# Optimization experiments

Measured on AMD Instinct MI355X. Metric: run time of the kernel, lower is better.

Reference implementation:

```python
"""Hybrid decoder block: parallel multi-scale causal pooling mixer and native sparse attention (NSA),
merged by per-channel sigmoid gates (Griffin-style), followed by one output projection.

Inputs: x (BATCH, SEQ, D_MODEL) float32 plus per-layer parameters stacked over DEPTH.
Output: (BATCH, SEQ, D_MODEL) = final RMSNorm of the residual stream.
"""
import jax, jax.numpy as jnp
from jax import lax
import numpy as np

D_MODEL = 2048
BATCH = 1
SEQ = 8192
DEPTH = 1

POOL_WIDTH = D_MODEL // 2
POOL_WINDOWS = (2, 4, 8, 16)
N_POOL_GROUPS = len(POOL_WINDOWS)
POOL_GROUP = POOL_WIDTH // N_POOL_GROUPS
N_Q_HEADS = 16
N_KV_HEADS = 4
GROUP = N_Q_HEADS // N_KV_HEADS
HEAD_DIM = D_MODEL // N_Q_HEADS
NSA_WIDTH = N_Q_HEADS * HEAD_DIM
KV_WIDTH = N_KV_HEADS * HEAD_DIM
CMP_BLOCK = 32
CMP_STRIDE = 16
CMP_HIDDEN = 2 * HEAD_DIM
SEL_BLOCK = 64
N_SEL = 16
WINDOW = 512
Q_BLOCK = 128
ROPE_THETA = 10000.0
EPS = 1e-6
NEG = -1e30
FORCE = 1e6
N_BRANCHES = 2
IN_SPLITS = (POOL_WIDTH, POOL_WIDTH, NSA_WIDTH, KV_WIDTH, KV_WIDTH, KV_WIDTH, KV_WIDTH,
             KV_WIDTH, KV_WIDTH, NSA_WIDTH, 3 * N_Q_HEADS)
D_IN = sum(IN_SPLITS)


def rmsnorm(x, w):
    xf = x.astype(jnp.float32)
    y = xf * lax.rsqrt(jnp.mean(xf * xf, axis=-1, keepdims=True) + EPS)
    return (y * w.astype(jnp.float32)).astype(x.dtype)


def rope(x, pos):
    half = HEAD_DIM // 2
    inv = ROPE_THETA ** (-jnp.arange(half, dtype=jnp.float32) / half)
    ang = pos.astype(jnp.float32)[:, None] * inv[None, :]
    cos = jnp.cos(ang)[None, :, None, :]
    sin = jnp.sin(ang)[None, :, None, :]
    xf = x.astype(jnp.float32)
    x1, x2 = xf[..., :half], xf[..., half:]
    return jnp.concatenate([x1 * cos - x2 * sin, x2 * cos + x1 * sin], axis=-1).astype(x.dtype)


def pool_mixer(u, mix, scale):
    b, s, _ = u.shape
    ug = u.reshape(b, s, N_POOL_GROUPS, POOL_GROUP)
    uf = ug.astype(jnp.float32)
    c = jnp.pad(jnp.cumsum(uf, axis=1), ((0, 0), (1, 0), (0, 0), (0, 0)))
    t = np.arange(s)
    win = np.array(POOL_WINDOWS)
    lo = np.maximum(t[:, None] + 1 - win[None, :], 0)
    cnt = jnp.asarray(np.minimum(t[:, None] + 1, win[None, :]).astype(np.float32))
    c_lo = c[:, lo, np.arange(N_POOL_GROUPS)[None, :]]
    mean = (c[:, 1:] - c_lo) / cnt[None, :, :, None]
    pooled = (mean - uf).astype(u.dtype)
    z = jnp.einsum("bsgc,gcd->bsgd", pooled, mix).reshape(b, s, POOL_WIDTH)
    return z * scale


def compress(kraw, pe, w1, w2):
    s = kraw.shape[1]
    n_cmp = (s - CMP_BLOCK) // CMP_STRIDE + 1
    idx = np.arange(n_cmp)[:, None] * CMP_STRIDE + np.arange(CMP_BLOCK)[None, :]
    kb = kraw[:, idx] + pe[None, None, :, None, :]
    hdn = jax.nn.silu(jnp.einsum("bnlhd,ldf->bnhf", kb, w1))
    return jnp.einsum("bnhf,fe->bnhe", hdn, w2)


def nsa_attention(q, kc, vc, ks, vs, kw, vw, gates):
    b, s = q.shape[0], q.shape[1]
    n_cmp = kc.shape[1]
    n_blk = s // SEL_BLOCK
    n_sel = min(N_SEL, n_blk)
    scale = HEAD_DIM ** -0.5
    cmp_end = jnp.arange(n_cmp) * CMP_STRIDE + CMP_BLOCK - 1
    ratio = SEL_BLOCK // CMP_STRIDE
    sub = CMP_BLOCK // CMP_STRIDE
    sel_idx = (np.arange(n_blk)[:, None, None] * ratio + np.arange(ratio)[None, :, None]
               - np.arange(sub)[None, None, :]).reshape(n_blk, ratio * sub)
    sel_valid = jnp.asarray((sel_idx >= 0) & (sel_idx < n_cmp))
    sel_idx = np.clip(sel_idx, 0, n_cmp - 1)
    ks_blk = ks.reshape(b, n_blk, SEL_BLOCK, N_KV_HEADS, HEAD_DIM).transpose(0, 3, 1, 2, 4)
    vs_blk = vs.reshape(b, n_blk, SEL_BLOCK, N_KV_HEADS, HEAD_DIM).transpose(0, 3, 1, 2, 4)
    kw_pad = jnp.pad(kw, ((0, 0), (WINDOW, 0), (0, 0), (0, 0)))
    vw_pad = jnp.pad(vw, ((0, 0), (WINDOW, 0), (0, 0), (0, 0)))
    gather = jax.vmap(jax.vmap(lambda kt, ix: kt[ix]))
    jblk = jnp.arange(n_blk)

    def block(i):
        s0 = i * Q_BLOCK
        qb = lax.dynamic_slice_in_dim(q, s0, Q_BLOCK, axis=1)
        gb = lax.dynamic_slice_in_dim(gates, s0, Q_BLOCK, axis=1)
        tpos = s0 + jnp.arange(Q_BLOCK)
        sc = jnp.einsum("bqhgd,bnhd->bhgqn", qb, kc, preferred_element_type=jnp.float32) * scale
        cvalid = cmp_end[None, :] <= tpos[:, None]
        p_c = jnp.where(cvalid, jax.nn.softmax(jnp.where(cvalid, sc, NEG), axis=-1), 0.0)
        o_c = jnp.einsum("bhgqn,bnhe->bqhge", p_c.astype(vc.dtype), vc)
        imp_c = p_c.sum(axis=2)
        imp = jnp.where(sel_valid, imp_c[..., sel_idx], 0.0).sum(-1)
        jt = (tpos // SEL_BLOCK)[:, None]
        forced = (jblk[None, :] == 0) | (jblk[None, :] == jt) | (jblk[None, :] == jt - 1)
        imp = jnp.where(forced, FORCE, imp)
        imp = jnp.where(jblk[None, :] > jt, NEG, imp)
        _, top = lax.top_k(imp, n_sel)
        kg = gather(ks_blk, top)
        vg = gather(vs_blk, top)
        kpos = top[..., None] * SEL_BLOCK + jnp.arange(SEL_BLOCK)
        svalid = kpos <= tpos[None, None, :, None, None]
        ss = jnp.einsum("bqhgd,bhqnld->bhgqnl", qb, kg, preferred_element_type=jnp.float32) * scale
        ss = jnp.where(svalid[:, :, None], ss, NEG)
        p_s = jax.nn.softmax(ss.reshape(ss.shape[:4] + (-1,)), axis=-1).reshape(ss.shape)
        o_s = jnp.einsum("bhgqnl,bhqnle->bqhge", p_s.astype(vg.dtype), vg)
        kwb = lax.dynamic_slice_in_dim(kw_pad, s0, WINDOW + Q_BLOCK, axis=1)
        vwb = lax.dynamic_slice_in_dim(vw_pad, s0, WINDOW + Q_BLOCK, axis=1)
        wpos = s0 - WINDOW + jnp.arange(WINDOW + Q_BLOCK)
        diff = tpos[:, None] - wpos[None, :]
        wvalid = (diff >= 0) & (diff < WINDOW) & (wpos[None, :] >= 0)
        sw = jnp.einsum("bqhgd,bkhd->bhgqk", qb, kwb, preferred_element_type=jnp.float32) * scale
        p_w = jax.nn.softmax(jnp.where(wvalid, sw, NEG), axis=-1)
        o_w = jnp.einsum("bhgqk,bkhe->bqhge", p_w.astype(vwb.dtype), vwb)
        return gb[..., 0:1] * o_c + gb[..., 1:2] * o_s + gb[..., 2:3] * o_w

    out = lax.map(block, jnp.arange(s // Q_BLOCK))
    return out.transpose(1, 0, 2, 3, 4, 5).reshape(b, s, NSA_WIDTH)


def setup_inputs(seed: int = 0) -> dict:
    key = jax.random.key(seed)
    ks = jax.random.split(key, 20)
    f32 = jnp.float32
    nrm = lambda k, shape, fan: jax.random.normal(k, shape, f32) * (fan ** -0.5)
    L = DEPTH
    return {
        "x": jax.random.normal(ks[0], (BATCH, SEQ, D_MODEL), f32),
        "norm_w": 1.0 + 0.05 * jax.random.normal(ks[1], (L, D_MODEL), f32),
        "w_in": nrm(ks[2], (L, D_MODEL, D_IN), D_MODEL),
        "pool_mix": nrm(ks[3], (L, N_POOL_GROUPS, POOL_GROUP, POOL_GROUP), POOL_GROUP),
        "pool_scale": 1.0 + 0.1 * jax.random.normal(ks[4], (L, POOL_WIDTH), f32),
        "cmp_pe_k": 0.1 * jax.random.normal(ks[5], (L, CMP_BLOCK, HEAD_DIM), f32),
        "cmp_w1_k": nrm(ks[6], (L, CMP_BLOCK, HEAD_DIM, CMP_HIDDEN), CMP_BLOCK * HEAD_DIM),
        "cmp_w2_k": nrm(ks[7], (L, CMP_HIDDEN, HEAD_DIM), CMP_HIDDEN),
        "cmp_pe_v": 0.1 * jax.random.normal(ks[8], (L, CMP_BLOCK, HEAD_DIM), f32),
        "cmp_w1_v": nrm(ks[9], (L, CMP_BLOCK, HEAD_DIM, CMP_HIDDEN), CMP_BLOCK * HEAD_DIM),
        "cmp_w2_v": nrm(ks[10], (L, CMP_HIDDEN, HEAD_DIM), CMP_HIDDEN),
        "w_pool_out": nrm(ks[11], (L, POOL_WIDTH, D_MODEL), POOL_WIDTH),
        "w_nsa_out": nrm(ks[12], (L, NSA_WIDTH, D_MODEL), NSA_WIDTH),
        "w_merge": nrm(ks[13], (L, D_MODEL, N_BRANCHES * D_MODEL), D_MODEL),
        "b_merge": 0.01 * jax.random.normal(ks[14], (L, N_BRANCHES * D_MODEL), f32),
        "w_out": nrm(ks[15], (L, D_MODEL, D_MODEL), D_MODEL),
        "final_norm_w": 1.0 + 0.05 * jax.random.normal(ks[16], (D_MODEL,), f32),
    }


def reference(x, norm_w, w_in, pool_mix, pool_scale, cmp_pe_k, cmp_w1_k, cmp_w2_k,
              cmp_pe_v, cmp_w1_v, cmp_w2_v, w_pool_out, w_nsa_out, w_merge, b_merge,
              w_out, final_norm_w):
    b, s, _ = x.shape
    pos = jnp.arange(s)
    n_cmp = (s - CMP_BLOCK) // CMP_STRIDE + 1
    cmp_pos = jnp.arange(n_cmp) * CMP_STRIDE + CMP_BLOCK - 1
    split_at = np.cumsum(IN_SPLITS)[:-1].tolist()
    for layer in range(DEPTH):
        h = rmsnorm(x, norm_w[layer])
        proj = h @ w_in[layer]
        (u_pool, g_pool, q, kc_raw, vc_raw, k_sel, v_sel, k_win, v_win,
         g_nsa, g_br) = jnp.split(proj, split_at, axis=-1)
        y_pool = pool_mixer(u_pool, pool_mix[layer], pool_scale[layer]) * jax.nn.silu(g_pool)
        y_a = y_pool @ w_pool_out[layer]
        heads = lambda t, n: t.reshape(b, s, n, HEAD_DIM)
        qh = rope(heads(q, N_Q_HEADS), pos).reshape(b, s, N_KV_HEADS, GROUP, HEAD_DIM)
        kc = rope(compress(heads(kc_raw, N_KV_HEADS), cmp_pe_k[layer], cmp_w1_k[layer],
                           cmp_w2_k[layer]), cmp_pos)
        vc = compress(heads(vc_raw, N_KV_HEADS), cmp_pe_v[layer], cmp_w1_v[layer], cmp_w2_v[layer])
        ksh = rope(heads(k_sel, N_KV_HEADS), pos)
        kwh = rope(heads(k_win, N_KV_HEADS), pos)
        gates = jax.nn.sigmoid(g_br).reshape(b, s, N_KV_HEADS, GROUP, 3)
        o_nsa = nsa_attention(qh, kc, vc, ksh, heads(v_sel, N_KV_HEADS), kwh,
                              heads(v_win, N_KV_HEADS), gates)
        y_b = (o_nsa * jax.nn.silu(g_nsa)) @ w_nsa_out[layer]
        gm = jax.nn.sigmoid(h @ w_merge[layer] + b_merge[layer]).reshape(b, s, N_BRANCHES, D_MODEL)
        merged = gm[:, :, 0] * y_a + gm[:, :, 1] * y_b
        x = x + merged @ w_out[layer]
    return rmsnorm(x, final_norm_w)
```

## Files before the change

kernel.hip:

```cpp
#include <hip/hip_runtime.h>
#include <cstdio>
#include <cstdint>

#define LAS __attribute__((address_space(3)))
#define GAS __attribute__((address_space(1)))
typedef unsigned short bf16_t;
typedef short bf16x8 __attribute__((ext_vector_type(8)));
typedef short s16x4 __attribute__((ext_vector_type(4)));
typedef float f32x4 __attribute__((ext_vector_type(4)));
typedef float f32x16 __attribute__((ext_vector_type(16)));
typedef unsigned u32x4 __attribute__((ext_vector_type(4)));
typedef unsigned u32x2 __attribute__((ext_vector_type(2)));
typedef float f32x2_t __attribute__((ext_vector_type(2)));
typedef __bf16 bf16x2_t __attribute__((ext_vector_type(2)));

#ifndef EXP_QKT2
#define EXP_QKT2 0
#endif
#ifndef DUP_PHASE
#define DUP_PHASE -1
#endif
#ifndef N_LAUNCHES_PER_PHASE
#define N_LAUNCHES_PER_PHASE 0
#endif

constexpr int S = 8192, DM = 2048, NCAT = 13568;
constexpr int HD = 128, NKV = 4, NCMP = 511;
constexpr float EPS = 1e-6f;

constexpr size_t MiB = 1u << 20;
constexpr size_t WS_CTL = 0, CTL_BYTES = 1 * MiB;
constexpr size_t WS_WCAT = 1 * MiB;
constexpr size_t WS_SLAB = WS_WCAT;
constexpr size_t WS_ONSA = WS_WCAT;
constexpr size_t WS_MIXT = 54 * MiB;
constexpr size_t WS_WPOT = 55 * MiB;
constexpr size_t WS_WNOT = 59 * MiB;
constexpr size_t WS_WOT  = 67 * MiB;
constexpr size_t WS_W1KT = 75 * MiB, WS_W1VT = 77 * MiB;
constexpr size_t WS_W2KT = 79 * MiB, WS_W2VT = 79 * MiB + 65536;
constexpr size_t WS_B1P  = 80 * MiB + 262144;
constexpr size_t WS_B1   = 79 * MiB + 131072 + 32768;
constexpr size_t WS_KC   = 79 * MiB + 262144, WS_VC = 79 * MiB + 786432;
constexpr size_t WS_ROPE = 81 * MiB;
constexpr size_t WS_SSQ  = 85 * MiB;
constexpr size_t WS_H    = 86 * MiB;
constexpr size_t WS_U    = 118 * MiB, WS_GP = 134 * MiB;
constexpr size_t WS_YAG  = WS_U;
constexpr size_t WS_Q    = 150 * MiB;
constexpr size_t WS_KCR  = 182 * MiB, WS_VCR = 190 * MiB, WS_KS = 198 * MiB, WS_VS = 206 * MiB, WS_KW = 214 * MiB, WS_VW = 222 * MiB;
constexpr size_t WS_GN   = 230 * MiB;
constexpr size_t WS_GBR  = 262 * MiB;
constexpr size_t WS_K8S = 198 * MiB, WS_K8W = 202 * MiB;
constexpr size_t WS_V8S = 206 * MiB, WS_V8W = 210 * MiB;
constexpr size_t WS_V8TS = 214 * MiB, WS_V8TW = 218 * MiB;
constexpr size_t WS_Q8   = 266 * MiB;
constexpr size_t WS_END  = 282 * MiB;
constexpr int CW_BAR = 4096;

constexpr int RING_BYTES = 131072;
constexpr int LDSCTL_OFF = RING_BYTES, MISC_OFF = LDSCTL_OFF + 320;
constexpr int LDS_BYTES = 147456;
constexpr int NWAVES = 8;

#define LDS_WAIT() asm volatile("s_waitcnt lgkmcnt(0)" ::: "memory")
#define VM_WAIT() asm volatile("s_waitcnt vmcnt(0)" ::: "memory")

__device__ __forceinline__ unsigned cvtpk(float lo, float hi) { f32x2_t v = {lo, hi}; bf16x2_t b = __builtin_convertvector(v, bf16x2_t); return __builtin_bit_cast(unsigned, b); }
__device__ __forceinline__ unsigned cvt4_fp8(float a, float b, float c, float d) { int w = __builtin_amdgcn_cvt_pk_fp8_f32(a, b, 0, false); return (unsigned)__builtin_amdgcn_cvt_pk_fp8_f32(c, d, w, true); }
__device__ __forceinline__ float bf2f(unsigned short h) { return __builtin_bit_cast(float, (unsigned)h << 16); }
__device__ __forceinline__ float bflo(unsigned w) { return __builtin_bit_cast(float, w << 16); }
__device__ __forceinline__ float bfhi(unsigned w) { return __builtin_bit_cast(float, w & 0xffff0000u); }
__device__ __forceinline__ float sigmoidf_(float x) { return __builtin_amdgcn_rcpf(1.0f + __expf(-x)); }
__device__ __forceinline__ float siluf_(float x) { return x * __builtin_amdgcn_rcpf(1.0f + __expf(-x)); }
__device__ __forceinline__ int otid() { int t = threadIdx.x; asm volatile("" : "+v"(t)); return t; }
__device__ __forceinline__ unsigned dpp_x1(unsigned v) { return __builtin_amdgcn_update_dpp(0u, v, 0xB1, 0xF, 0xF, false); }
__device__ __forceinline__ unsigned dpp_x2(unsigned v) { return __builtin_amdgcn_update_dpp(0u, v, 0x4E, 0xF, 0xF, false); }
__device__ __forceinline__ unsigned dpp_m8(unsigned v) { return __builtin_amdgcn_update_dpp(0u, v, 0x141, 0xF, 0xF, false); }
__device__ __forceinline__ float dpp_x1f(float v) { return __uint_as_float(dpp_x1(__float_as_uint(v))); }
__device__ __forceinline__ int crow(int r, int hi) { return (r & 3) + 8 * (r >> 2) + 4 * hi; }
__device__ __forceinline__ float wave_sum(float v) {
#pragma unroll
    for (int o = 1; o < 64; o <<= 1) v += __shfl_xor(v, o);
    return v;
}

#define XB_TMO      128
#define XB_XCNT(j)  (256  + 64 * (j))
#define XB_XSUB(j)  (1280 + 64 * (j))
#define XB_XGEN(j)  (2304 + 64 * (j))
#define XB_TOP      3328
#define XB_TOPGEN   3392
#define XCD_BAR_WORDS 3456
#define XB_SPIN_CAP (1u << 18)
__device__ __forceinline__ unsigned xb_ld(unsigned* p)              { return __hip_atomic_load(p, __ATOMIC_RELAXED, __HIP_MEMORY_SCOPE_AGENT); }
__device__ __forceinline__ unsigned xb_add(unsigned* p, unsigned v) { return __hip_atomic_fetch_add(p, v, __ATOMIC_RELAXED, __HIP_MEMORY_SCOPE_AGENT); }
__device__ __forceinline__ unsigned xb_xcc_id() { return (unsigned)__builtin_amdgcn_s_getreg((3 << 11) | 20) & 0xFu; }
#define XB_SPIN(cond, bar) do { unsigned _sp = 0; while (cond) { __builtin_amdgcn_s_sleep(1); \
    if ((++_sp & 255u) == 0u) { if (xb_ld(&(bar)[XB_TMO])) break; if (_sp > XB_SPIN_CAP) { atomicAdd(&(bar)[XB_TMO], 1u); break; } } } } while (0)
struct XcdBarrier { unsigned* bar; unsigned x; volatile LAS unsigned* st; };
__device__ __forceinline__ XcdBarrier xcd_barrier_post(unsigned* bar, volatile LAS unsigned* st) {
    XcdBarrier b; b.bar = bar; b.x = xb_xcc_id(); b.st = st;
    if (threadIdx.x == 0) (void)xb_add(&bar[XB_XCNT(b.x)], 1u);
    return b;
}
__device__ __forceinline__ void xcd_barrier_complete(unsigned* bar, unsigned x, unsigned& nloc, unsigned& nx) {
    const unsigned G = gridDim.x * gridDim.y * gridDim.z;
    unsigned sum, cnt, mine, sp = 0u;
    for (;;) {
        sum = 0u; cnt = 0u; mine = 0u;
#pragma unroll
        for (unsigned j = 0; j < 16; ++j) { const unsigned c = xb_ld(&bar[XB_XCNT(j)]); sum += c; cnt += (c > 0u) ? 1u : 0u; mine = (j == x) ? c : mine; }
        if (sum == G) break;
        __builtin_amdgcn_s_sleep(1);
        if ((++sp & 255u) == 0u) { if (xb_ld(&bar[XB_TMO])) break; if (sp > XB_SPIN_CAP) { atomicAdd(&bar[XB_TMO], 1u); break; } }
    }
    nloc = mine > 0u ? mine : 1u; nx = cnt > 0u ? cnt : 1u;
}
__device__ __forceinline__ void xcd_barrier(const XcdBarrier& b) {
    asm volatile("s_waitcnt vmcnt(0)" ::: "memory");
    __syncthreads();
    if (threadIdx.x == 0) {
        unsigned* bar = b.bar;
        __builtin_amdgcn_s_waitcnt(0);
        unsigned nloc = b.st[0], nx = b.st[1];
        if (nloc == 0u) { xcd_barrier_complete(bar, b.x, nloc, nx); b.st[0] = nloc; b.st[1] = nx; }
        const unsigned old = xb_add(&bar[XB_XSUB(b.x)], 1u);
        const unsigned gen = old / nloc;
        if (old + 1u == (gen + 1u) * nloc) {
            __builtin_amdgcn_fence(__ATOMIC_RELEASE, "agent");
            asm volatile("s_waitcnt vmcnt(0)" ::: "memory");
            const unsigned og = xb_add(&bar[XB_TOP], 1u);
            const unsigned tg = og / nx;
            if (og + 1u == (tg + 1u) * nx) xb_add(&bar[XB_TOPGEN], 1u);
            else XB_SPIN(xb_ld(&bar[XB_TOPGEN]) == tg, bar);
            __builtin_amdgcn_fence(__ATOMIC_ACQUIRE, "agent");
            xb_add(&bar[XB_XGEN(b.x)], 1u);
            asm volatile("s_waitcnt vmcnt(0)" ::: "memory");
        } else {
            XB_SPIN(xb_ld(&bar[XB_XGEN(b.x)]) == gen, bar);
            __builtin_amdgcn_fence(__ATOMIC_ACQUIRE, "agent");
            asm volatile("s_waitcnt vmcnt(0)" ::: "memory");
        }
    }
    __syncthreads();
}

namespace pg8 {
constexpr int BM = 256, BK = 64, HALF = 128, HTB = HALF * BK * 2, STAGE_BYTES = 8 * HTB, NXCD = 8, WGM = 8;
__host__ __device__ __forceinline__ int lds_byte(int r, int c) { const int st = (r >> 4) * 2 + (c >> 5), rr = r & 15, cc = c & 31, ob = rr * 64 + cc * 2; return st * 1024 + (ob ^ (((ob >> 9) & 1) << 5)); }
__host__ __device__ __forceinline__ void stage_rc(int b, int& R, int& C) { const int st = b / 1024, sb = b % 1024, swz = sb ^ (((sb >> 9) & 1) << 5); R = (st >> 1) * 16 + swz / 64; C = (st & 1) * 32 + (swz % 64) / 2; }
__host__ __device__ __forceinline__ int perm32(int rho) { const int n = rho >> 4, i = rho & 15; return 8 * (i >> 2) + 4 * n + (i & 3); }
struct Unit { int pm, pn; };
struct Gemm { const bf16_t* A; const bf16_t* Bt; int lda, ldb, K; };
struct AddrAffine { size_t tA, tB;
    __device__ __forceinline__ const char* A(const char* b, const Unit& u) const { return b + (size_t)u.pm * tA; }
    __device__ __forceinline__ const char* B(const char* b, const Unit& u) const { return b + (size_t)u.pn * tB; }
    __device__ __forceinline__ size_t ka(int t) const { return (size_t)t * (BK * 2); } };
struct AddrCmp { int ntile;
    __device__ __forceinline__ const char* A(const char* b, const Unit& u) const { return b + (size_t)(u.pm >> 3) * (8 * MiB) + (size_t)((u.pm >> 1) & 3) * (2 * MiB) + (size_t)(u.pm & 1) * (256 * 4096) + ka(u.pn * ntile); }
    __device__ __forceinline__ const char* B(const char* b, const Unit& u) const { return b + (size_t)(u.pm >> 3) * (2 * MiB) + (size_t)u.pn * ntile * (BK * 2); }
    __device__ __forceinline__ size_t ka(int t) const { return (size_t)t * (BK * 2); } };
struct StaticOrder {
    int nM, nN, nwg, G, c;
    __host__ __device__ void init(int M, int N, int G_, int c_) { nM = M / BM; nN = N / BM; nwg = nM * nN; G = G_; c = c_; }
    __host__ __device__ bool next(int i, Unit& u) const {
        const long L = (long)i * G + c; if (L >= nwg) return false;
        int wgid = (int)L; { const int q = nwg / NXCD, r = nwg % NXCD, xcd = wgid % NXCD, off = wgid / NXCD; wgid = (xcd < r ? xcd * (q + 1) : r * (q + 1) + (xcd - r) * q) + off; }
        const int nig = WGM * nN, gid = wgid / nig, fm = gid * WGM, gsz = (nM - fm) < WGM ? (nM - fm) : WGM;
        u.pm = fm + ((wgid % nig) % gsz); u.pn = (wgid % nig) / gsz; return true;
    }
};
template <class Epi, bool ALIGN_EPI, class Addr>
__device__ __forceinline__ void gemm_phase(LAS unsigned char* lds, const Gemm g, const StaticOrder& S, const Epi& E, const Addr& AD) {
    const int tid = otid(), wid = __builtin_amdgcn_readfirstlane(tid >> 6), lane = tid & 63, wr = wid >> 2, wc = wid & 3, fr = lane & 15, fq = lane >> 4;
    const int K = g.K, nt = K / BK;
    unsigned voffA[2], voffB[2];
#pragma unroll
    for (int i = 0; i < 2; ++i) { int R, C; stage_rc(tid * 16 + i * 8192, R, C); const int Rb = (R & ~31) + perm32(R & 31);
        voffA[i] = (unsigned)(R * g.lda + C) * 2u; voffB[i] = (unsigned)(Rb * g.ldb + C) * 2u; }
    const size_t kstep = (size_t)(BK * 2);
    const size_t hA = (size_t)HALF * g.lda * 2, hB = (size_t)HALF * g.ldb * 2;
    const unsigned ldsw = (unsigned)wid * 1024u;
    const int aoff = lds_byte(wr * 64 + fr, fq * 8), boff = lds_byte(wc * 32 + fr, fq * 8);
#define PG8_SA(b, h) (((b) * 2 + (h)) * HTB)
#define PG8_SB(b, h) ((4 + (b) * 2 + (h)) * HTB)
#define PG8_STAGE(bufoff, gbase, voff) do { _Pragma("unroll") for (int _i = 0; _i < 2; ++_i) \
        __builtin_amdgcn_global_load_lds((const unsigned*)((const char*)(gbase) + (voff)[_i]), (LAS unsigned*)(lds + (bufoff) + ldsw + _i * 8192), 16, 0, 0); } while (0)
#define PG8_LDA(dst, b, h) do { _Pragma("unroll") for (int m = 0; m < 4; ++m) _Pragma("unroll") for (int k = 0; k < 2; ++k) dst[m][k] = *(const LAS bf16x8*)(lds + PG8_SA(b, h) + aoff + m * 2048 + k * 1024); } while (0)
#define PG8_LDB(dst, b, h) do { _Pragma("unroll") for (int n = 0; n < 2; ++n) _Pragma("unroll") for (int k = 0; k < 2; ++k) dst[n][k] = *(const LAS bf16x8*)(lds + PG8_SB(b, h) + boff + n * 2048 + k * 1024); } while (0)
#define PG8_MMA(ai, bj, At, Bt) do { __builtin_amdgcn_s_setprio(1); _Pragma("unroll") for (int m = 0; m < 4; ++m) _Pragma("unroll") for (int n = 0; n < 2; ++n) _Pragma("unroll") for (int k = 0; k < 2; ++k) \
        acc[ai][bj][m][n] = __builtin_amdgcn_mfma_f32_16x16x32_bf16(Bt[n][k], At[m][k], acc[ai][bj][m][n], 0, 0, 0); __builtin_amdgcn_s_setprio(0); } while (0)
#define PG8_WAIT_V(n) asm volatile("s_waitcnt vmcnt(" #n ")" ::: "memory")
#define PG8_WAIT_L(n) asm volatile("s_waitcnt lgkmcnt(" #n ")" ::: "memory")
#define PG8_BAR __builtin_amdgcn_s_barrier()
#define PG8_SCHED __builtin_amdgcn_sched_barrier(0)
    Unit cur, nxt; int ui = 0;
    if (!S.next(0, cur)) return;
    f32x4 acc[2][2][4][2];
#pragma unroll
    for (int a = 0; a < 2; ++a)
#pragma unroll
        for (int b = 0; b < 2; ++b)
#pragma unroll
            for (int m = 0; m < 4; ++m)
#pragma unroll
                for (int n = 0; n < 2; ++n) acc[a][b][m][n] = (f32x4){0.f, 0.f, 0.f, 0.f};
    bf16x8 At[4][2], B0[2][2], B1[2][2];
    const char* cA = AD.A((const char*)g.A, cur); const char* cB = AD.B((const char*)g.Bt, cur);
    PG8_STAGE(PG8_SB(0, 0), cB, voffB); PG8_STAGE(PG8_SB(0, 1), cB + hB, voffB); PG8_STAGE(PG8_SA(0, 0), cA, voffA); PG8_STAGE(PG8_SA(0, 1), cA + hA, voffA);
    if (wr == 1) PG8_BAR;
    PG8_WAIT_V(2); PG8_BAR;
    PG8_STAGE(PG8_SB(1, 0), cB + kstep, voffB); PG8_STAGE(PG8_SA(1, 0), cA + kstep, voffA); PG8_STAGE(PG8_SB(1, 1), cB + hB + kstep, voffB);
    PG8_WAIT_V(6); PG8_BAR;
    for (;;) {
        const bool has_next = S.next(ui + 1, nxt);
        const char* nA = has_next ? AD.A((const char*)g.A, nxt) : cA; const char* nB = has_next ? AD.B((const char*)g.Bt, nxt) : cB;
        for (int t = 0; t < nt; t += 2) {
            const bool last = (t == nt - 2);
            const char* a1 = cA + AD.ka(t) + kstep;
            const char* a2 = last ? nA : cA + AD.ka(t + 2); const char* b2 = last ? nB : cB + (size_t)(t + 2) * kstep;
            const char* a3 = a2 + kstep; const char* b3 = b2 + kstep;
            PG8_LDB(B0, 0, 0); PG8_LDB(B1, 0, 1); PG8_SCHED; PG8_LDA(At, 0, 0); PG8_STAGE(PG8_SA(1, 1), a1 + hA, voffA);
            PG8_WAIT_V(8); PG8_WAIT_L(0); PG8_BAR; PG8_MMA(0, 0, At, B0); PG8_MMA(0, 1, At, B1); PG8_BAR; PG8_SCHED;
            PG8_LDA(At, 0, 1); PG8_STAGE(PG8_SB(0, 0), b2, voffB); PG8_STAGE(PG8_SB(0, 1), b2 + hB, voffB); PG8_STAGE(PG8_SA(0, 0), a2, voffA);
            PG8_WAIT_V(8); PG8_WAIT_L(0); PG8_BAR; PG8_MMA(1, 0, At, B0); PG8_MMA(1, 1, At, B1); PG8_BAR; PG8_SCHED;
            PG8_LDB(B0, 1, 0); PG8_LDB(B1, 1, 1); PG8_SCHED; PG8_LDA(At, 1, 0); PG8_STAGE(PG8_SA(0, 1), a2 + hA, voffA);
            PG8_WAIT_V(8); PG8_WAIT_L(0); PG8_BAR; PG8_MMA(0, 0, At, B0); PG8_MMA(0, 1, At, B1); PG8_BAR; PG8_SCHED;
            PG8_LDA(At, 1, 1); PG8_STAGE(PG8_SB(1, 0), b3, voffB); PG8_STAGE(PG8_SB(1, 1), b3 + hB, voffB); PG8_STAGE(PG8_SA(1, 0), a3, voffA);
            PG8_WAIT_V(8); PG8_WAIT_L(0); PG8_BAR; PG8_MMA(1, 0, At, B0); PG8_MMA(1, 1, At, B1); PG8_BAR; PG8_SCHED;
        }
        if constexpr (ALIGN_EPI) { if (wr == 0) PG8_BAR; }
        E(acc, cur, wr, wc, fr, fq);
        if (!has_next) break;
#pragma unroll
        for (int a = 0; a < 2; ++a)
#pragma unroll
            for (int b = 0; b < 2; ++b)
#pragma unroll
                for (int m = 0; m < 4; ++m)
#pragma unroll
                    for (int n = 0; n < 2; ++n) acc[a][b][m][n] = (f32x4){0.f, 0.f, 0.f, 0.f};
        cur = nxt; cA = nA; cB = nB; ++ui;
        if constexpr (ALIGN_EPI) { if (wr == 1) PG8_BAR; }
    }
    PG8_WAIT_V(0);
    if constexpr (!ALIGN_EPI) { if (wr == 0) PG8_BAR; }
    PG8_BAR;
#undef PG8_SA
#undef PG8_SB
#undef PG8_STAGE
#undef PG8_LDA
#undef PG8_LDB
#undef PG8_MMA
#undef PG8_WAIT_V
#undef PG8_WAIT_L
#undef PG8_BAR
#undef PG8_SCHED
}
template <class Epi>
__device__ __forceinline__ void gemm_phase2(LAS unsigned char* lds, const Gemm g0, const Gemm g1, const StaticOrder& S, const Epi& E) {
    const int tid = otid(), wid = __builtin_amdgcn_readfirstlane(tid >> 6), lane = tid & 63, wr = wid >> 2, wc = wid & 3, fr = lane & 15, fq = lane >> 4;
#define PG8_MKOFF(vA, vB, G) do { _Pragma("unroll") for (int i_ = 0; i_ < 2; ++i_) { int R_, C_; stage_rc(tid * 16 + i_ * 8192, R_, C_); const int Rb_ = (R_ & ~31) + perm32(R_ & 31); \
        (vA)[i_] = (unsigned)(R_ * (G).lda + C_) * 2u; (vB)[i_] = (unsigned)(Rb_ * (G).ldb + C_) * 2u; } } while (0)
    const size_t kstep = (size_t)(BK * 2);
    const size_t hA0 = (size_t)HALF * g0.lda * 2, hB0 = (size_t)HALF * g0.ldb * 2, hA1 = (size_t)HALF * g1.lda * 2, hB1 = (size_t)HALF * g1.ldb * 2;
    const unsigned ldsw = (unsigned)wid * 1024u;
    const int aoff = lds_byte(wr * 64 + fr, fq * 8), boff = lds_byte(wc * 32 + fr, fq * 8);
#define PG8_SA(b, h) (((b) * 2 + (h)) * HTB)
#define PG8_SB(b, h) ((4 + (b) * 2 + (h)) * HTB)
#define PG8_STAGE(bufoff, gbase, voff) do { _Pragma("unroll") for (int _i = 0; _i < 2; ++_i) \
        __builtin_amdgcn_global_load_lds((const unsigned*)((const char*)(gbase) + (voff)[_i]), (LAS unsigned*)(lds + (bufoff) + ldsw + _i * 8192), 16, 0, 0); } while (0)
#define PG8_LDA(dst, b, h) do { _Pragma("unroll") for (int m = 0; m < 4; ++m) _Pragma("unroll") for (int k = 0; k < 2; ++k) dst[m][k] = *(const LAS bf16x8*)(lds + PG8_SA(b, h) + aoff + m * 2048 + k * 1024); } while (0)
#define PG8_LDB(dst, b, h) do { _Pragma("unroll") for (int n = 0; n < 2; ++n) _Pragma("unroll") for (int k = 0; k < 2; ++k) dst[n][k] = *(const LAS bf16x8*)(lds + PG8_SB(b, h) + boff + n * 2048 + k * 1024); } while (0)
#define PG8_MMA(ai, bj, At, Bt) do { __builtin_amdgcn_s_setprio(1); _Pragma("unroll") for (int m = 0; m < 4; ++m) _Pragma("unroll") for (int n = 0; n < 2; ++n) _Pragma("unroll") for (int k = 0; k < 2; ++k) \
        acc[ai][bj][m][n] = __builtin_amdgcn_mfma_f32_16x16x32_bf16(Bt[n][k], At[m][k], acc[ai][bj][m][n], 0, 0, 0); __builtin_amdgcn_s_setprio(0); } while (0)
#define PG8_WAIT_V(n) asm volatile("s_waitcnt vmcnt(" #n ")" ::: "memory")
#define PG8_WAIT_L(n) asm volatile("s_waitcnt lgkmcnt(" #n ")" ::: "memory")
#define PG8_BAR __builtin_amdgcn_s_barrier()
#define PG8_SCHED __builtin_amdgcn_sched_barrier(0)
    Unit cur; int kind = 0;
    if (!S.next(0, cur)) return;
    f32x4 acc[2][2][4][2];
#pragma unroll
    for (int a = 0; a < 2; ++a)
#pragma unroll
        for (int b = 0; b < 2; ++b)
#pragma unroll
            for (int m = 0; m < 4; ++m)
#pragma unroll
                for (int n = 0; n < 2; ++n) acc[a][b][m][n] = (f32x4){0.f, 0.f, 0.f, 0.f};
    bf16x8 At[4][2], B0[2][2], B1[2][2];
    const char* cA = (const char*)g0.A + (size_t)cur.pm * (2 * hA0); const char* cB = (const char*)g0.Bt + (size_t)cur.pn * (2 * hB0);
    unsigned voffA[2], voffB[2]; PG8_MKOFF(voffA, voffB, g0); size_t hA = hA0, hB = hB0;
    PG8_STAGE(PG8_SB(0, 0), cB, voffB); PG8_STAGE(PG8_SB(0, 1), cB + hB, voffB); PG8_STAGE(PG8_SA(0, 0), cA, voffA); PG8_STAGE(PG8_SA(0, 1), cA + hA, voffA);
    if (wr == 1) PG8_BAR;
    PG8_WAIT_V(2); PG8_BAR;
    PG8_STAGE(PG8_SB(1, 0), cB + kstep, voffB); PG8_STAGE(PG8_SA(1, 0), cA + kstep, voffA); PG8_STAGE(PG8_SB(1, 1), cB + hB + kstep, voffB);
    PG8_WAIT_V(6); PG8_BAR;
    for (;;) {
        const bool has_next = kind == 0;
        const int nt = (kind == 0 ? g0.K : g1.K) / BK;
        const char* nA = has_next ? (const char*)g1.A + (size_t)cur.pm * (2 * hA1) : cA; const char* nB = has_next ? (const char*)g1.Bt + (size_t)cur.pn * (2 * hB1) : cB;
        for (int t = 0; t < nt; t += 2) {
            const bool last = (t == nt - 2);
            const char* a1 = cA + (size_t)(t + 1) * kstep;
            const char* a2 = last ? nA : cA + (size_t)(t + 2) * kstep; const char* b2 = last ? nB : cB + (size_t)(t + 2) * kstep;
            const char* a3 = a2 + kstep; const char* b3 = b2 + kstep;
            const bool sw = last && has_next;
            unsigned voffAn[2] = {voffA[0], voffA[1]}, voffBn[2] = {voffB[0], voffB[1]}; if (sw) PG8_MKOFF(voffAn, voffBn, g1);
            const size_t hAn = sw ? hA1 : hA, hBn = sw ? hB1 : hB;
            PG8_LDB(B0, 0, 0); PG8_LDB(B1, 0, 1); PG8_SCHED; PG8_LDA(At, 0, 0); PG8_STAGE(PG8_SA(1, 1), a1 + hA, voffA);
            PG8_WAIT_V(8); PG8_WAIT_L(0); PG8_BAR; PG8_MMA(0, 0, At, B0); PG8_MMA(0, 1, At, B1); PG8_BAR; PG8_SCHED;
            PG8_LDA(At, 0, 1); PG8_STAGE(PG8_SB(0, 0), b2, voffBn); PG8_STAGE(PG8_SB(0, 1), b2 + hBn, voffBn); PG8_STAGE(PG8_SA(0, 0), a2, voffAn);
            PG8_WAIT_V(8); PG8_WAIT_L(0); PG8_BAR; PG8_MMA(1, 0, At, B0); PG8_MMA(1, 1, At, B1); PG8_BAR; PG8_SCHED;
            PG8_LDB(B0, 1, 0); PG8_LDB(B1, 1, 1); PG8_SCHED; PG8_LDA(At, 1, 0); PG8_STAGE(PG8_SA(0, 1), a2 + hAn, voffAn);
            PG8_WAIT_V(8); PG8_WAIT_L(0); PG8_BAR; PG8_MMA(0, 0, At, B0); PG8_MMA(0, 1, At, B1); PG8_BAR; PG8_SCHED;
            PG8_LDA(At, 1, 1); PG8_STAGE(PG8_SB(1, 0), b3, voffBn); PG8_STAGE(PG8_SB(1, 1), b3 + hBn, voffBn); PG8_STAGE(PG8_SA(1, 0), a3, voffAn);
            PG8_WAIT_V(8); PG8_WAIT_L(0); PG8_BAR; PG8_MMA(1, 0, At, B0); PG8_MMA(1, 1, At, B1); PG8_BAR; PG8_SCHED;
        }
        if (wr == 0) PG8_BAR;
        E(acc, cur, kind, wr, wc, fr, fq);
        if (!has_next) break;
#pragma unroll
        for (int a = 0; a < 2; ++a)
#pragma unroll
            for (int b = 0; b < 2; ++b)
#pragma unroll
                for (int m = 0; m < 4; ++m)
#pragma unroll
                    for (int n = 0; n < 2; ++n) acc[a][b][m][n] = (f32x4){0.f, 0.f, 0.f, 0.f};
        cA = nA; cB = nB; kind = 1; PG8_MKOFF(voffA, voffB, g1); hA = hA1; hB = hB1;
        if (wr == 1) PG8_BAR;
    }
    PG8_WAIT_V(0);
    PG8_BAR;
#undef PG8_SA
#undef PG8_SB
#undef PG8_STAGE
#undef PG8_LDA
#undef PG8_LDB
#undef PG8_MMA
#undef PG8_WAIT_V
#undef PG8_WAIT_L
#undef PG8_BAR
#undef PG8_SCHED
#undef PG8_MKOFF
}
}

typedef f32x4 Acc[2][2][4][2];
__device__ __forceinline__ u32x4 pack8(f32x4 a, f32x4 b) { u32x4 w; w.x = cvtpk(a[0], a[1]); w.y = cvtpk(a[2], a[3]); w.z = cvtpk(b[0], b[1]); w.w = cvtpk(b[2], b[3]); return w; }
__device__ __forceinline__ void unpack8(u32x4 w, f32x4& a, f32x4& b) { a = (f32x4){bflo(w.x), bfhi(w.x), bflo(w.y), bfhi(w.y)}; b = (f32x4){bflo(w.z), bfhi(w.z), bflo(w.w), bfhi(w.w)}; }

struct EpiInProj {
    unsigned char* ws; bf16_t* gm; const float* bmerge;
    __device__ __forceinline__ void operator()(const Acc& acc, const pg8::Unit& u, int wr, int wc, int fr, int fq) const {
        const int pn = u.pn;
        bf16_t* dst; int ldc, cb, mode; size_t bjs = 128; unsigned char* dst8 = nullptr;
        if (pn < 4)       { dst = (bf16_t*)(ws + WS_U);   ldc = 1024; cb = pn * 256;        mode = 0; }
        else if (pn < 8)  { dst = (bf16_t*)(ws + WS_GP);  ldc = 1024; cb = (pn - 4) * 256;  mode = 1; }
        else if (pn < 16) { dst = (bf16_t*)(ws + WS_Q);   ldc = 2048; cb = (pn - 8) * 256;  mode = 3; dst8 = ws + WS_Q8; }
        else if (pn < 28) { const int k = (pn - 16) >> 1; dst = (bf16_t*)(ws + WS_KCR + (size_t)k * (8 * MiB)); ldc = 512; cb = ((pn - 16) & 1) * 256; mode = (k == 2 || k == 4) ? 3 : 0;
                            if (k < 2) { ldc = 128; cb = 0; bjs = (size_t)S * 128; dst += (size_t)((pn - 16) & 1) * 2 * S * 128; }
                            else { dst8 = ws + (k == 2 ? WS_K8S : k == 3 ? WS_V8S : k == 4 ? WS_K8W : WS_V8W); dst = nullptr; } }
        else if (pn < 36) { dst = (bf16_t*)(ws + WS_GN);  ldc = 2048; cb = (pn - 28) * 256; mode = 1; }
        else if (pn < 52) { dst = gm;                     ldc = 4096; cb = (pn - 36) * 256; mode = 2; }
        else              { dst = (bf16_t*)(ws + WS_GBR); ldc = 256;  cb = 0;               mode = 4; }
        const int row0 = u.pm * 256 + wr * 64 + fr, cl = wc * 32 + 8 * fq, col0 = cb + cl;
        const float* rcos = (const float*)(ws + WS_ROPE); const float* rsin = rcos + (size_t)S * 64;
#pragma unroll
        for (int ai = 0; ai < 2; ++ai)
#pragma unroll
            for (int m = 0; m < 4; ++m) {
                const int row = row0 + ai * 128 + m * 16;
                bf16_t* rowp = dst + (size_t)row * ldc + col0;
                f32x4 cs0, cs1, sn0, sn1;
                if (mode == 3) { const int i0 = (cl & 127) >> 1; cs0 = *(const f32x4*)(rcos + (size_t)row * 64 + i0); sn0 = *(const f32x4*)(rsin + (size_t)row * 64 + i0); }
#pragma unroll
                for (int bj = 0; bj < 2; ++bj) {
                    f32x4 v0 = acc[ai][bj][m][0], v1 = acc[ai][bj][m][1];
                    if (mode == 1) { for (int e = 0; e < 4; ++e) { v0[e] = siluf_(v0[e]); v1[e] = siluf_(v1[e]); } }
                    else if (mode == 2 || mode == 4) { if (mode == 2) { v0 = v0 + *(const f32x4*)(bmerge + col0 + bj * 128); v1 = v1 + *(const f32x4*)(bmerge + col0 + bj * 128 + 4); } for (int e = 0; e < 4; ++e) { v0[e] = sigmoidf_(v0[e]); v1[e] = sigmoidf_(v1[e]); } }
                    else if (mode == 3) {
                        f32x4 o0, o1;
                        o0[0] = v0[0] * cs0[0] - v0[1] * sn0[0]; o0[1] = v0[1] * cs0[0] + v0[0] * sn0[0];
                        o0[2] = v0[2] * cs0[1] - v0[3] * sn0[1]; o0[3] = v0[3] * cs0[1] + v0[2] * sn0[1];
                        o1[0] = v1[0] * cs0[2] - v1[1] * sn0[2]; o1[1] = v1[1] * cs0[2] + v1[0] * sn0[2];
                        o1[2] = v1[2] * cs0[3] - v1[3] * sn0[3]; o1[3] = v1[3] * cs0[3] + v1[2] * sn0[3];
                        v0 = o0; v1 = o1;
                    }
                    if (dst) *(u32x4*)(rowp + bj * bjs) = pack8(v0, v1);
                    if (dst8) { u32x2 w8; w8.x = cvt4_fp8(v0[0], v0[1], v0[2], v0[3]); w8.y = cvt4_fp8(v1[0], v1[1], v1[2], v1[3]); *(u32x2*)(dst8 + (size_t)row * ldc + col0 + bj * 128) = w8; }
                }
            }
    }
};
struct EpiYa {
    bf16_t* yag; const bf16_t* gm;
    __device__ __forceinline__ void operator()(const Acc& acc, const pg8::Unit& u, int wr, int wc, int fr, int fq) const {
        const int row0 = u.pm * 256 + wr * 64 + fr, col0 = u.pn * 256 + wc * 32 + 8 * fq;
#pragma unroll
        for (int ai = 0; ai < 2; ++ai)
#pragma unroll
            for (int m = 0; m < 4; ++m) { int ro_ = ai * 128 + m * 16; asm volatile("" : "+v"(ro_)); const size_t r = (size_t)(row0 + ro_);
#pragma unroll
                for (int bj = 0; bj < 2; ++bj) { f32x4 g0, g1; unpack8(*(const u32x4*)(gm + r * 4096 + col0 + bj * 128), g0, g1);
                    *(u32x4*)(yag + r * 2048 + col0 + bj * 128) = pack8(acc[ai][bj][m][0] * g0, acc[ai][bj][m][1] * g1); } }
    }
};
struct EpiYb {
    bf16_t* merged; const bf16_t* yag; const bf16_t* gm;
    __device__ __forceinline__ void operator()(const Acc& acc, const pg8::Unit& u, int wr, int wc, int fr, int fq) const {
        const int row0 = u.pm * 256 + wr * 64 + fr, col0 = u.pn * 256 + wc * 32 + 8 * fq;
#pragma unroll
        for (int ai = 0; ai < 2; ++ai)
#pragma unroll
            for (int m = 0; m < 4; ++m) { int ro_ = ai * 128 + m * 16; asm volatile("" : "+v"(ro_)); const size_t r = (size_t)(row0 + ro_);
#pragma unroll
                for (int bj = 0; bj < 2; ++bj) { f32x4 g0, g1, y0, y1; unpack8(*(const u32x4*)(gm + r * 4096 + 2048 + col0 + bj * 128), g0, g1);
                    unpack8(*(const u32x4*)(yag + r * 2048 + col0 + bj * 128), y0, y1);
                    *(u32x4*)(merged + r * 2048 + col0 + bj * 128) = pack8(y0 + acc[ai][bj][m][0] * g0, y1 + acc[ai][bj][m][1] * g1); } }
    }
};
struct EpiYaYb {
    EpiYa ya; EpiYb yb;
    __device__ __forceinline__ void operator()(const Acc& acc, const pg8::Unit& u, int kind, int wr, int wc, int fr, int fq) const {
        if (kind == 0) { ya(acc, u, wr, wc, fr, fq); asm volatile("s_waitcnt vmcnt(0)" ::: "memory"); } else yb(acc, u, wr, wc, fr, fq);
    }
};
constexpr int NSPLIT = 8;
struct EpiSlab {
    float* slab;
    __device__ __forceinline__ void operator()(const Acc& acc, const pg8::Unit& u, int wr, int wc, int fr, int fq) const {
        float* base = slab + ((size_t)((u.pm >> 3) * NSPLIT + u.pn) * 2048 + (size_t)(u.pm & 7) * 256 + wr * 64 + fr) * 256 + wc * 32 + 8 * fq;
#pragma unroll
        for (int ai = 0; ai < 2; ++ai)
#pragma unroll
            for (int m = 0; m < 4; ++m)
#pragma unroll
                for (int bj = 0; bj < 2; ++bj) { float* p = base + (size_t)(ai * 128 + m * 16) * 256 + bj * 128; *(f32x4*)p = acc[ai][bj][m][0]; *(f32x4*)(p + 4) = acc[ai][bj][m][1]; }
    }
};
constexpr int CW_PANEL = 16384;
constexpr int EPI_LDS_OFF = RING_BYTES + 1024;
struct EpiOut {
    float* out; const float* x; float* ssq; const float* fw; unsigned* ctl; LAS unsigned char* lds;
    __device__ __forceinline__ void operator()(const Acc& acc_, const pg8::Unit& u, int wr, int wc, int fr, int fq) const {
        Acc& acc = const_cast<Acc&>(acc_);
        const int tid = otid();
        const int row0 = u.pm * 256 + wr * 64 + fr, col0 = u.pn * 256 + wc * 32 + 8 * fq;
        LAS float* rs = (LAS float*)(lds + EPI_LDS_OFF);
#pragma unroll
        for (int ai = 0; ai < 2; ++ai)
#pragma unroll
            for (int m = 0; m < 4; ++m) { const size_t r = (size_t)(row0 + ai * 128 + m * 16); float q = 0.f;
#pragma unroll
                for (int bj = 0; bj < 2; ++bj)
#pragma unroll
                    for (int n = 0; n < 2; ++n) { const size_t o = r * 2048 + col0 + bj * 128 + 4 * n; const f32x4 v = *(const f32x4*)(x + o) + acc[ai][bj][m][n];
                        acc[ai][bj][m][n] = v; q += (v[0] * v[0] + v[1] * v[1]) + (v[2] * v[2] + v[3] * v[3]); }
                q += __shfl_xor(q, 16); q += __shfl_xor(q, 32);
                if (fq == 0) __hip_atomic_store((unsigned*)(ssq + (size_t)(u.pn * 4 + wc) * S + r), __float_as_uint(q), __ATOMIC_RELAXED, __HIP_MEMORY_SCOPE_AGENT); }
        asm volatile("s_waitcnt vmcnt(0)" ::: "memory");
        __syncthreads();
        if (tid == 0) { unsigned* c = ctl + CW_PANEL + 64 * u.pm;
            __hip_atomic_fetch_add(c, 1u, __ATOMIC_RELAXED, __HIP_MEMORY_SCOPE_AGENT);
            unsigned sp = 0; while (__hip_atomic_load(c, __ATOMIC_RELAXED, __HIP_MEMORY_SCOPE_AGENT) < 8u) { __builtin_amdgcn_s_sleep(2); if (++sp > (1u << 22)) break; }
            __builtin_amdgcn_fence(__ATOMIC_ACQUIRE, "agent"); asm volatile("s_waitcnt vmcnt(0)" ::: "memory"); }
        __syncthreads();
        if (tid < 256) { const size_t r = (size_t)u.pm * 256 + tid; float s = 0.f;
#pragma unroll 8
            for (int p = 0; p < 32; ++p) s += __uint_as_float(__hip_atomic_load((unsigned*)(ssq + (size_t)p * S + r), __ATOMIC_RELAXED, __HIP_MEMORY_SCOPE_AGENT));
            rs[tid] = 1.0f / sqrtf(s * (1.f / DM) + EPS); }
        __syncthreads();
#pragma unroll
        for (int ai = 0; ai < 2; ++ai)
#pragma unroll
            for (int m = 0; m < 4; ++m) { const int rl = wr * 64 + fr + ai * 128 + m * 16; const float sc = rs[rl]; const size_t r = (size_t)u.pm * 256 + rl;
#pragma unroll
                for (int bj = 0; bj < 2; ++bj)
#pragma unroll
                    for (int n = 0; n < 2; ++n) { const size_t o = r * 2048 + col0 + bj * 128 + 4 * n; *(f32x4*)(out + o) = acc[ai][bj][m][n] * sc * *(const f32x4*)(fw + col0 + bj * 128 + 4 * n); } }
    }
};

struct Args { const float* in[17]; float* out; unsigned char* ws; int ph_lo, ph_hi; };
struct Frame { LAS unsigned char* lds; int tid, lane, wave, vcu, G; };

__device__ __forceinline__ int ropeperm(int d) { return d < 64 ? 2 * d : 2 * (d - 64) + 1; }
__device__ __forceinline__ void transpose_item(const float* W, int ldw, int Nvalid, bf16_t* WT, int ldt, int row_off, bool perm, LAS float* scr, int kb, int nb, int lane) {
    const int k0 = 64 * kb, n0 = 32 * nb, cq = lane & 7, rb = lane >> 3; const bool ok = n0 + cq * 4 < Nvalid;
    f32x4 v[8];
#pragma unroll
    for (int i = 0; i < 8; ++i) v[i] = ok ? *(const f32x4*)(W + (size_t)(k0 + i * 8 + rb) * ldw + n0 + cq * 4) : (f32x4){0.f, 0.f, 0.f, 0.f};
#pragma unroll
    for (int i = 0; i < 8; ++i) *(LAS f32x4*)(scr + (i * 8 + rb) * 32 + ((cq ^ i) << 2)) = v[i];
    LDS_WAIT(); asm volatile("" ::: "memory");
#pragma unroll
    for (int j = 0; j < 4; ++j) { const int idx = lane + 64 * j, n = idx >> 3, c = idx & 7; const LAS float* s = scr + (8 * c) * 32 + ((((n >> 2) ^ c) << 2) | (n & 3));
        u32x4 o; o.x = cvtpk(s[0 * 32], s[1 * 32]); o.y = cvtpk(s[2 * 32], s[3 * 32]); o.z = cvtpk(s[4 * 32], s[5 * 32]); o.w = cvtpk(s[6 * 32], s[7 * 32]);
        const int ng = n0 + n;
        if (ng < Nvalid) { const int dr = perm ? ((ng & ~127) | ropeperm(ng & 127)) : ng; *(GAS u32x4*)(WT + (size_t)(row_off + dr) * ldt + k0 + 8 * c) = o; } }
    LDS_WAIT(); asm volatile("" ::: "memory");
}

__device__ __forceinline__ void p0_prologue(const Frame& F, const Args& a) {
    unsigned char* ws = a.ws;
    LAS float* scr = (LAS float*)(F.lds + F.wave * 8192);
    const int gw = F.vcu * NWAVES + F.wave, NGW = F.G * NWAVES, lane = F.lane;
    constexpr int I_WIN = 32 * 258, I_WM = 32 * 128;
    for (int it = gw; it < I_WIN + I_WM; it += NGW) {
        int r = it;
        if (r < I_WIN) { const int kb = r / 258, nb = 32 + r % 258, n0 = nb * 32;
            const bool perm = (n0 >= 2048 && n0 < 4096) || (n0 >= 5120 && n0 < 5632) || (n0 >= 6144 && n0 < 6656);
            transpose_item(a.in[2], 9264, 9264, (bf16_t*)(ws + WS_WCAT), 2048, nb >= 288 ? 4096 : 0, perm, scr, kb, nb, lane); continue; } r -= I_WIN;
        transpose_item(a.in[13], 4096, 4096, (bf16_t*)(ws + WS_WCAT), 2048, 9216, false, scr, r / 128, r % 128, lane);
    }
    {
        const float* win = a.in[2]; const float* mix = a.in[3]; bf16_t* WC = (bf16_t*)(ws + WS_WCAT); const int r = lane & 31, hh = lane >> 5;
        for (int it = gw; it < 1024; it += NGW) {
            const int g = it >> 8, d0 = ((it >> 5) & 7) * 32, kin0 = (it & 31) * 64;
            f32x16 acc0 = f32x16{}, acc1 = f32x16{};
            const float* ap = mix + (size_t)g * 65536 + (size_t)(8 * hh) * 256 + d0 + r;
            const float* bp0 = win + (size_t)(kin0 + r) * 9264 + g * 256 + 8 * hh; const float* bp1 = bp0 + (size_t)32 * 9264;
#pragma unroll 4
            for (int k = 0; k < 16; ++k) {
                f32x4 a0, a1;
#pragma unroll
                for (int j = 0; j < 4; ++j) { a0[j] = ap[(size_t)(k * 16 + j) * 256]; a1[j] = ap[(size_t)(k * 16 + 4 + j) * 256]; }
                const u32x4 af = pack8(a0, a1), b0 = pack8(*(const f32x4*)(bp0 + k * 16), *(const f32x4*)(bp0 + k * 16 + 4)), b1 = pack8(*(const f32x4*)(bp1 + k * 16), *(const f32x4*)(bp1 + k * 16 + 4));
                acc0 = __builtin_amdgcn_mfma_f32_32x32x16_bf16(__builtin_bit_cast(bf16x8, af), __builtin_bit_cast(bf16x8, b0), acc0, 0, 0, 0);
                acc1 = __builtin_amdgcn_mfma_f32_32x32x16_bf16(__builtin_bit_cast(bf16x8, af), __builtin_bit_cast(bf16x8, b1), acc1, 0, 0, 0);
            }
#pragma unroll
            for (int e = 0; e < 16; ++e) { int ee = e; asm volatile("" : "+v"(ee)); bf16_t* rowp = WC + (size_t)(g * 256 + d0 + crow(ee, hh)) * 2048 + kin0 + r;
                const float v0 = acc0[e], v1 = acc1[e], n0_ = dpp_x1f(v0), n1_ = dpp_x1f(v1);
                if ((r & 1) == 0) { *(unsigned*)rowp = cvtpk(v0, n0_); *(unsigned*)(rowp + 32) = cvtpk(v1, n1_); } }
        }
    }
    for (int i = gw * 64 + lane; i < 53248; i += NGW * 64) *(GAS u32x4*)(ws + WS_WCAT + (size_t)13360 * 4096 + (size_t)i * 16) = (u32x4){0u, 0u, 0u, 0u};
    {
        const float* x = a.in[0]; const float* nw = a.in[1]; bf16_t* H = (bf16_t*)(ws + WS_H);
        f32x4 wv[8];
#pragma unroll
        for (int j = 0; j < 8; ++j) wv[j] = *((const f32x4*)nw + lane + 64 * j);
        for (int m = gw; m < S; m += NGW) {
            const f32x4* xr = (const f32x4*)(x + (size_t)m * DM) + lane; f32x4 v[8]; float s = 0.f;
#pragma unroll
            for (int j = 0; j < 8; ++j) { v[j] = xr[64 * j]; s += (v[j][0] * v[j][0] + v[j][1] * v[j][1]) + (v[j][2] * v[j][2] + v[j][3] * v[j][3]); }
            const float rstd = 1.0f / sqrtf(wave_sum(s) * (1.f / DM) + EPS);
            u32x2* o = (u32x2*)(H + (size_t)m * DM) + lane;
#pragma unroll
            for (int j = 0; j < 8; ++j) { const f32x4 y = v[j] * rstd * wv[j]; u32x2 w; w.x = cvtpk(y[0], y[1]); w.y = cvtpk(y[2], y[3]); o[64 * j] = w; }
        }
    }
    {
        float* rcos = (float*)(ws + WS_ROPE); float* rsin = rcos + (size_t)S * 64;
        for (int e = gw * 64 + lane; e < S * 64; e += NGW * 64) {
            const int pos = e >> 6, i = e & 63;
            double inv = 1.0, b = 0.86596432336006535;
            for (int k = i; k; k >>= 1) { if (k & 1) inv *= b; b *= b; }
            const double t = (double)pos * inv * 0.15915494309189535;
            const float fr = (float)(t - floor(t));
            rcos[e] = __builtin_amdgcn_cosf(fr); rsin[e] = __builtin_amdgcn_sinf(fr);
        }
    }
}
__device__ __forceinline__ void p1_late_weights(const Frame& F, const Args& a, int cw, int NCW) {
    unsigned char* ws = a.ws;
    LAS float* scr = (LAS float*)(F.lds + F.wave * 8192);
    const int lane = F.lane;
    constexpr int I_NO = 32 * 64, I_O = 32 * 64, I_PO = 16 * 64, I_W1 = 64 * 8, I_W2 = 4 * 4, I_B1 = 512;
    constexpr int NITEMS = I_NO + I_O + I_PO + 2 * I_W1 + 2 * I_W2 + I_B1;
    for (int it = cw; it < NITEMS; it += NCW) {
        int r = it;
        if (r < I_W1) { transpose_item(a.in[6], 256, 256, (bf16_t*)(ws + WS_W1KT), 4096, 0, false, scr, r / 8, r % 8, lane); continue; } r -= I_W1;
        if (r < I_W1) { transpose_item(a.in[9], 256, 256, (bf16_t*)(ws + WS_W1VT), 4096, 0, false, scr, r / 8, r % 8, lane); continue; } r -= I_W1;
        if (r < I_B1) {
            const int which = r >> 8, fb = (r >> 6) & 3, ch = r & 63, f = fb * 64 + lane;
            const float* pe = a.in[which ? 8 : 5]; const float* w1 = a.in[which ? 9 : 6]; float s = 0.f;
#pragma unroll 16
            for (int k = ch * 64; k < ch * 64 + 64; ++k) s += pe[k] * w1[(size_t)k * 256 + f];
            ((float*)(ws + WS_B1P))[(which * 64 + ch) * 256 + f] = s; continue; } r -= I_B1;
        if (r < I_W2) { transpose_item(a.in[7], 128, 128, (bf16_t*)(ws + WS_W2KT), 256, 0, true, scr, r / 4, r % 4, lane); continue; } r -= I_W2;
        if (r < I_W2) { transpose_item(a.in[10], 128, 128, (bf16_t*)(ws + WS_W2VT), 256, 0, false, scr, r / 4, r % 4, lane); continue; } r -= I_W2;
        if (r < I_PO) { transpose_item(a.in[11], 2048, 2048, (bf16_t*)(ws + WS_WPOT), 1024, 0, false, scr, r / 64, r % 64, lane); continue; } r -= I_PO;
        if (r < I_NO) { transpose_item(a.in[12], 2048, 2048, (bf16_t*)(ws + WS_WNOT), 2048, 0, false, scr, r / 64, r % 64, lane); continue; } r -= I_NO;
        transpose_item(a.in[15], 2048, 2048, (bf16_t*)(ws + WS_WOT), 2048, 0, false, scr, r / 64, r % 64, lane);
    }
}

template <int W>
__device__ __forceinline__ void ypool_item(const bf16_t* __restrict__ U, const bf16_t* __restrict__ GP, bf16_t* __restrict__ Y, const float* __restrict__ scale, int c, int t0) {
    u32x4 x[W + 7], gq[8];
#pragma unroll
    for (int k = 0; k < W + 7; ++k) { const int r = t0 - (W - 1) + k; x[k] = r >= 0 ? *(const u32x4*)(U + (size_t)r * 1024 + c) : (u32x4){0u, 0u, 0u, 0u}; }
#pragma unroll
    for (int k = 0; k < 8; ++k) gq[k] = *(const u32x4*)(GP + (size_t)(t0 + k) * 1024 + c);
    const f32x4 sc0 = *(const f32x4*)(scale + c), sc1 = *(const f32x4*)(scale + c + 4);
    f32x4 s0 = {0.f, 0.f, 0.f, 0.f}, s1 = s0, a0, a1;
#pragma unroll
    for (int k = 0; k < W - 1; ++k) { unpack8(x[k], a0, a1); s0 = s0 + a0; s1 = s1 + a1; }
#pragma unroll
    for (int k = 0; k < 8; ++k) { const int t = t0 + k;
        unpack8(x[W - 1 + k], a0, a1); s0 = s0 + a0; s1 = s1 + a1;
        const int cnt = (t + 1 < W) ? t + 1 : W; const float ic = 1.0f / (float)cnt;
        f32x4 g0, g1; unpack8(gq[k], g0, g1);
        *(u32x4*)(Y + (size_t)t * 1024 + c) = pack8((s0 * ic - a0) * sc0 * g0, (s1 * ic - a1) * sc1 * g1);
        f32x4 b0, b1; unpack8(x[k], b0, b1); s0 = s0 - b0; s1 = s1 - b1; }
}
__device__ __forceinline__ void p2_ypool(const Frame& F, unsigned char* ws, const float* __restrict__ scale, int cw, int NCW) {
    const bf16_t* __restrict__ U = (const bf16_t*)(ws + WS_U); const bf16_t* __restrict__ GP = (const bf16_t*)(ws + WS_GP); bf16_t* __restrict__ Y = (bf16_t*)(ws + WS_H + 16 * MiB);
    for (int wi = cw; wi < 4 * 512; wi += NCW) {
        const int g = wi & 3, t0 = ((wi >> 2) * 2 + (F.lane >> 5)) * 8, c = (g * 32 + (F.lane & 31)) * 8;
        if (g == 0) ypool_item<2>(U, GP, Y, scale, c, t0); else if (g == 1) ypool_item<4>(U, GP, Y, scale, c, t0);
        else if (g == 2) ypool_item<8>(U, GP, Y, scale, c, t0); else ypool_item<16>(U, GP, Y, scale, c, t0);
    }
}
__device__ __forceinline__ void p2_vt8(const Frame& F, unsigned char* ws, int cw, int NCW) {
    const int lane = F.lane;
    for (int it = cw; it < 1024; it += NCW) {
        const int which = it >> 9, h = (it >> 7) & 3, j = it & 127;
        const unsigned char* V8 = ws + (which ? WS_V8W : WS_V8S) + (size_t)(64 * j) * 512 + h * 128 + 2 * lane;
        unsigned char* T = ws + (which ? WS_V8TW : WS_V8TS) + (size_t)(h * 128 + j) * 8192 + (size_t)(2 * lane) * 64;
#pragma unroll
        for (int hb = 0; hb < 2; ++hb) {
            unsigned short e[32];
#pragma unroll
            for (int jj = 0; jj < 32; ++jj) { const int key = jj < 16 ? crow(jj, hb) : 32 + crow(jj - 16, hb); e[jj] = *(const unsigned short*)(V8 + (size_t)key * 512); }
            u32x4 a0, a1, b0, b1;
#pragma unroll
            for (int q = 0; q < 4; ++q) {
                a0[q] = (unsigned)(e[4*q] & 0xff) | ((unsigned)(e[4*q+1] & 0xff) << 8) | ((unsigned)(e[4*q+2] & 0xff) << 16) | ((unsigned)(e[4*q+3] & 0xff) << 24);
                a1[q] = (unsigned)(e[16+4*q] & 0xff) | ((unsigned)(e[16+4*q+1] & 0xff) << 8) | ((unsigned)(e[16+4*q+2] & 0xff) << 16) | ((unsigned)(e[16+4*q+3] & 0xff) << 24);
                b0[q] = (unsigned)(e[4*q] >> 8) | ((unsigned)(e[4*q+1] >> 8) << 8) | ((unsigned)(e[4*q+2] >> 8) << 16) | ((unsigned)(e[4*q+3] >> 8) << 24);
                b1[q] = (unsigned)(e[16+4*q] >> 8) | ((unsigned)(e[16+4*q+1] >> 8) << 8) | ((unsigned)(e[16+4*q+2] >> 8) << 16) | ((unsigned)(e[16+4*q+3] >> 8) << 24); }
            *(u32x4*)(T + hb * 32) = a0; *(u32x4*)(T + hb * 32 + 16) = a1; *(u32x4*)(T + 64 + hb * 32) = b0; *(u32x4*)(T + 64 + hb * 32 + 16) = b1;
        }
    }
}

__device__ __forceinline__ void p3_compress2(const Frame& F, unsigned char* ws, int cwg, int NCWG) {
    const int tid = F.tid, lane = F.lane, r = lane & 31, hh = lane >> 5, wave = F.wave;
    const float* rcos = (const float*)(ws + WS_ROPE); const float* rsin = rcos + (size_t)S * 64;
    LAS bf16_t* hl = (LAS bf16_t*)F.lds;
    for (int it = cwg; it < 128; it += NCWG) {
        const int which = it >> 6, rt = it & 63;
        { const int row = tid >> 4, f0 = (tid & 15) * 16;
          const float* sl = (const float*)(ws + WS_SLAB) + ((size_t)(which * NSPLIT) * 2048 + rt * 32 + row) * 256 + f0; const float* b1 = (const float*)(ws + WS_B1) + which * 256 + f0;
          f32x4 s[4];
#pragma unroll
          for (int q = 0; q < 4; ++q) s[q] = *(const f32x4*)(b1 + 4 * q);
#pragma unroll
          for (int ks = 0; ks < NSPLIT; ++ks)
#pragma unroll
              for (int q = 0; q < 4; ++q) s[q] = s[q] + *(const f32x4*)(sl + (size_t)ks * 2048 * 256 + 4 * q);
#pragma unroll
          for (int q = 0; q < 4; ++q)
#pragma unroll
              for (int e = 0; e < 4; ++e) s[q][e] = siluf_(s[q][e]);
          *(LAS u32x4*)(hl + row * 264 + f0) = pack8(s[0], s[1]); *(LAS u32x4*)(hl + row * 264 + f0 + 8) = pack8(s[2], s[3]); }
        __syncthreads();
        if (wave < 4) {
            const int ct = wave, row = rt * 32 + r;
            const bf16_t* W2 = (const bf16_t*)(ws + (which ? WS_W2VT : WS_W2KT)) + (size_t)(ct * 32 + r) * 256 + hh * 8;
            f32x16 acc = f32x16{};
#pragma unroll 4
            for (int k = 0; k < 16; ++k) acc = __builtin_amdgcn_mfma_f32_32x32x16_bf16(*(const bf16x8*)(W2 + k * 16), *(const LAS bf16x8*)(hl + r * 264 + k * 16 + hh * 8), acc, 0, 0, 0);
            const int n = row & 511; bf16_t* dst = (bf16_t*)(ws + (which ? WS_VC : WS_KC)) + (size_t)row * 128 + ct * 32 + 4 * hh;
            const int pos = (16 * n + 31) > S - 1 ? S - 1 : 16 * n + 31;
#pragma unroll
            for (int gq = 0; gq < 4; ++gq) {
                float v0 = acc[4 * gq], v1 = acc[4 * gq + 1], v2 = acc[4 * gq + 2], v3 = acc[4 * gq + 3];
                if (which == 0) { const int i = (ct * 32 + 8 * gq + 4 * hh) >> 1; const float c0 = rcos[(size_t)pos * 64 + i], s0 = rsin[(size_t)pos * 64 + i], c1 = rcos[(size_t)pos * 64 + i + 1], s1 = rsin[(size_t)pos * 64 + i + 1];
                    const float o0 = v0 * c0 - v1 * s0, o1 = v1 * c0 + v0 * s0, o2 = v2 * c1 - v3 * s1, o3 = v3 * c1 + v2 * s1; v0 = o0; v1 = o1; v2 = o2; v3 = o3; }
                u32x2 w; w.x = cvtpk(v0, v1); w.y = cvtpk(v2, v3); if (n == 511) { w.x = 0u; w.y = 0u; }
                *(u32x2*)(dst + 8 * gq) = w;
            }
        }
        __syncthreads();
    }
}

namespace nsa {
constexpr int SHM_V = 16384, SHM_K = 16384;
constexpr int L_V = 0, L_K = 3 * SHM_V, L_WS = L_K + 2 * SHM_K, L_IMP = L_WS + NWAVES * 64 * 4, IMP_LD = 129, L_SELM = L_IMP + 64 * IMP_LD * 4, L_END = L_SELM + 64 * 8 * 2;
static_assert(L_END <= RING_BYTES, "attention LDS");
constexpr float SCALE = 0.08838834764831845f, C2 = 1.4426950408889634f * SCALE, THR = 8.f;
#define KSWZ(row, colB) ((row) * 256 + ((colB) ^ (((row) & 7) << 4)))
#define SBAR() __builtin_amdgcn_sched_barrier(0)
#define LADD(p, v) (void)__hip_atomic_fetch_add((p), (v), __ATOMIC_RELAXED, __HIP_MEMORY_SCOPE_WORKGROUP)
__device__ __forceinline__ int v_st(int k, int c) { const int kk = (k & ~0xC) | ((k & 4) << 1) | ((k & 8) >> 1); return ((kk >> 3) * 4 + (c >> 5)) * 512 + ((kk & 7) * 32 + (c & 31)) * 2; }
__device__ __forceinline__ int v_rd_base(int lane) { return ((lane & 3) << 3) | (((lane >> 2) & 3) << 6) | (((lane >> 4) & 1) << 5) | (((lane >> 5) & 1) << 8); }
constexpr int v_rd_off(int d0, int ks, int half) { return d0 * 512 + ks * 4096 + half * 2048; }
__device__ __forceinline__ unsigned cvtpk_a(float lo, float hi) { unsigned r; asm volatile("v_cvt_pk_bf16_f32 %0, %1, %2" : "=v"(r) : "v"(lo), "v"(hi)); return r; }

__device__ __forceinline__ void mask_range(f32x16& p0, f32x16& p1, int dq, unsigned Wn) {
    const float NEG = -__builtin_inff();
#pragma unroll
    for (int r = 0; r < 16; ++r) { const int c = (r & 3) + 8 * (r >> 2);
        if ((unsigned)(dq + c) >= Wn) p0[r] = NEG;
        if ((unsigned)(dq + c + 32) >= Wn) p1[r] = NEG; }
}
__device__ __forceinline__ void mask_row(f32x16& p0, f32x16& p1, bool keep) {
    const float NEG = -__builtin_inff();
#pragma unroll
    for (int r = 0; r < 16; ++r) { p0[r] = keep ? p0[r] : NEG; p1[r] = keep ? p1[r] : NEG; }
}
__device__ __forceinline__ float rowmax32(const f32x16& p0, const f32x16& p1) {
    float pmax = p0[0];
#pragma unroll
    for (int r = 1; r < 16; ++r) pmax = fmaxf(pmax, p0[r]);
#pragma unroll
    for (int r = 0; r < 16; ++r) pmax = fmaxf(pmax, p1[r]);
    auto rr = __builtin_amdgcn_permlane32_swap(__float_as_uint(pmax), __float_as_uint(pmax), false, false);
    return fmaxf(__uint_as_float(rr[0]), __uint_as_float(rr[1]));
}
__device__ __forceinline__ float rowsum32(const f32x16& p0, const f32x16& p1) {
    float ps = 0.f;
#pragma unroll
    for (int r = 0; r < 16; ++r) ps += p0[r];
#pragma unroll
    for (int r = 0; r < 16; ++r) ps += p1[r];
    auto rr = __builtin_amdgcn_permlane32_swap(__float_as_uint(ps), __float_as_uint(ps), false, false);
    return __uint_as_float(rr[0]) + __uint_as_float(rr[1]);
}
__device__ __forceinline__ void pack_p(const f32x16& p0, const f32x16& p1, bf16x8& pa0, bf16x8& pa1, bf16x8& pa2, bf16x8& pa3) {
#define PK4(P, B_, OUT) do { unsigned a0 = cvtpk_a(P[B_+0], P[B_+1]), a1 = cvtpk_a(P[B_+2], P[B_+3]);                          \
        unsigned b0 = cvtpk_a(P[B_+4], P[B_+5]), b1 = cvtpk_a(P[B_+6], P[B_+7]);                                             \
        auto r0 = __builtin_amdgcn_permlane32_swap(a0, b0, false, false); auto r1 = __builtin_amdgcn_permlane32_swap(a1, b1, false, false); \
        u32x4 w = {r0[0], r1[0], r0[1], r1[1]}; OUT = __builtin_bit_cast(bf16x8, w); } while (0)
    PK4(p0, 0, pa0); PK4(p0, 8, pa1); PK4(p1, 0, pa2); PK4(p1, 8, pa3);
#undef PK4
}
__device__ __forceinline__ void qkt(f32x16& p0, f32x16& p1, const LAS unsigned char* K_buf, int r32, int hi, const bf16x8* qr) {
    p0 = f32x16{}; p1 = f32x16{};
    const LAS unsigned char* kb[4];
#pragma unroll
    for (int dd = 0; dd < 4; ++dd) kb[dd] = K_buf + KSWZ(r32, (dd * 16 + hi * 8) * 2);
#define KLD(F, d0) do { const LAS unsigned char* a_ = kb[(d0) & 3] + ((d0) >> 2) * 128; F##0 = *(const LAS bf16x8*)(a_); F##1 = *(const LAS bf16x8*)(a_ + 32 * 256); \
        const LAS unsigned char* c_ = kb[((d0) + 1) & 3] + (((d0) + 1) >> 2) * 128; F##2 = *(const LAS bf16x8*)(c_); F##3 = *(const LAS bf16x8*)(c_ + 32 * 256); } while (0)
#define KMM(F, d0) do { p0 = __builtin_amdgcn_mfma_f32_32x32x16_bf16(F##0, qr[d0], p0, 0, 0, 0); p1 = __builtin_amdgcn_mfma_f32_32x32x16_bf16(F##1, qr[d0], p1, 0, 0, 0); \
        p0 = __builtin_amdgcn_mfma_f32_32x32x16_bf16(F##2, qr[(d0) + 1], p0, 0, 0, 0); p1 = __builtin_amdgcn_mfma_f32_32x32x16_bf16(F##3, qr[(d0) + 1], p1, 0, 0, 0); } while (0)
    bf16x8 fa0, fa1, fa2, fa3, fb0, fb1, fb2, fb3;
    KLD(fa, 0); KLD(fb, 2); SBAR();
    KMM(fa, 0); KLD(fa, 4); SBAR();
    KMM(fb, 2); KLD(fb, 6); SBAR();
    KMM(fa, 4); SBAR();
    KMM(fb, 6);
#undef KLD
#undef KMM
}
struct VF8 { s16x4 l0, h0, l1, h1, l2, h2, l3, h3; };
#define TRRD(dst, off) asm volatile("ds_read_b64_tr_b16 %0, %1 offset:%2" : "=&v"(dst) : "v"(vb0), "i"(off) : "memory")
__device__ __forceinline__ void pv_read0(VF8& f, int vb0) {
    constexpr int b_ = v_rd_off(0, 0, 0);
    TRRD(f.l0, b_); TRRD(f.h0, b_ + 2048); TRRD(f.l1, b_ + 4096); TRRD(f.h1, b_ + 6144); TRRD(f.l2, b_ + 8192); TRRD(f.h2, b_ + 10240); TRRD(f.l3, b_ + 12288); TRRD(f.h3, b_ + 14336);
}
__device__ __forceinline__ void pv_tile(f32x16* o, int vb0, bf16x8 pa0, bf16x8 pa1, bf16x8 pa2, bf16x8 pa3, VF8& f) {
#define PV_MM(d0, l0, h0, l1, h1, l2, h2, l3, h3) do { \
        o[d0] = __builtin_amdgcn_mfma_f32_32x32x16_bf16(pa0, (bf16x8){l0[0], l0[1], l0[2], l0[3], h0[0], h0[1], h0[2], h0[3]}, o[d0], 0, 0, 0);   \
        o[d0] = __builtin_amdgcn_mfma_f32_32x32x16_bf16(pa1, (bf16x8){l1[0], l1[1], l1[2], l1[3], h1[0], h1[1], h1[2], h1[3]}, o[d0], 0, 0, 0);   \
        o[d0] = __builtin_amdgcn_mfma_f32_32x32x16_bf16(pa2, (bf16x8){l2[0], l2[1], l2[2], l2[3], h2[0], h2[1], h2[2], h2[3]}, o[d0], 0, 0, 0);   \
        o[d0] = __builtin_amdgcn_mfma_f32_32x32x16_bf16(pa3, (bf16x8){l3[0], l3[1], l3[2], l3[3], h3[0], h3[1], h3[2], h3[3]}, o[d0], 0, 0, 0); } while (0)
#define PV_D0(d0) do { s16x4 l0, l1, l2, l3, h0, h1, h2, h3; constexpr int b_ = v_rd_off(d0, 0, 0); \
        TRRD(l0, b_); TRRD(h0, b_ + 2048); TRRD(l1, b_ + 4096); TRRD(h1, b_ + 6144); TRRD(l2, b_ + 8192); TRRD(h2, b_ + 10240); TRRD(l3, b_ + 12288); TRRD(h3, b_ + 14336); \
        asm volatile("s_waitcnt lgkmcnt(0)" ::: "memory"); SBAR(); PV_MM(d0, l0, h0, l1, h1, l2, h2, l3, h3); } while (0)
    asm volatile("s_waitcnt lgkmcnt(0)" ::: "memory"); SBAR(); PV_MM(0, f.l0, f.h0, f.l1, f.h1, f.l2, f.h2, f.l3, f.h3);
    PV_D0(1); PV_D0(2); PV_D0(3);
#undef PV_D0
#undef PV_MM
}
#undef TRRD

enum { M_C1 = 0, M_C2 = 1, M_S = 2, M_W = 3 };
struct Stage { bf16x8 k0, k1, v0, v1; };
__device__ __forceinline__ void stage_load(Stage& sg, const bf16_t* Kp, const bf16_t* Vp, int ld, int j, bool hasv) {
    const int tid = otid(), sr = tid >> 4, sc = (tid & 15) * 8; const size_t k0_ = (size_t)j * 64;
    sg.k0 = *(const bf16x8*)(Kp + (k0_ + sr) * ld + sc); sg.k1 = *(const bf16x8*)(Kp + (k0_ + 32 + sr) * ld + sc);
    if (hasv) { sg.v0 = *(const bf16x8*)(Vp + (k0_ + sr) * ld + sc); sg.v1 = *(const bf16x8*)(Vp + (k0_ + 32 + sr) * ld + sc); }
}
struct RowState { float m, l; };
template <int MODE>
__device__ __forceinline__ void attn_pass(LAS unsigned char* lds, const bf16_t* Kp, const bf16_t* Vp, int ld, int j_lo, int j_hi, const bf16x8* qr, int t, int Tq, const u32x4 sel,
                                          RowState& st, float invl, f32x16* o, bool do_imp, Stage& sg) {
    constexpr bool HASV = MODE != M_C1;
    const int tid = otid(), wid = __builtin_amdgcn_readfirstlane(tid >> 6), lane = tid & 63, r32 = lane & 31, hi = lane >> 5;
    LAS unsigned char* V_lds = lds + L_V; LAS unsigned char* K_lds = lds + L_K;
    LAS float* wsf = (LAS float*)(lds + L_WS) + wid * 64; LAS float* al_l = wsf + 32;
    const int sr = tid >> 4, sc = (tid & 15) * 8, vst0 = v_st(sr, sc), vst1 = v_st(32 + sr, sc), kws = KSWZ(sr, sc * 2);
    const int vb0 = (int)(uintptr_t)V_lds + v_rd_base(lane);
    const int NT = j_hi - j_lo;
#define st_k0 sg.k0
#define st_k1 sg.k1
#define st_v0 sg.v0
#define st_v1 sg.v1
    float m_reg = st.m, l_reg = st.l;
#define SLOAD(j) do { const size_t k0_ = (size_t)(j) * 64; st_k0 = *(const bf16x8*)(Kp + (k0_ + sr) * ld + sc); st_k1 = *(const bf16x8*)(Kp + (k0_ + 32 + sr) * ld + sc); \
        if (HASV) { st_v0 = *(const bf16x8*)(Vp + (k0_ + sr) * ld + sc); st_v1 = *(const bf16x8*)(Vp + (k0_ + 32 + sr) * ld + sc); } } while (0)
#define SWRITE(kof, vof) do { *(LAS bf16x8*)(K_lds + (kof) + kws) = st_k0; *(LAS bf16x8*)(K_lds + (kof) + kws + 32 * 256) = st_k1; \
        if (HASV) { *(LAS bf16x8*)(V_lds + (vof) + vst0) = st_v0; *(LAS bf16x8*)(V_lds + (vof) + vst1) = st_v1; } } while (0)
    const bool late = HASV && wid >= 4;
    bf16x8 pa0, pa1, pa2, pa3;
    SWRITE(0, 0);
    __syncthreads();
    int kof = 0, vof = 0, vprev = 0;
    for (int idx = 0; idx < NT; ++idx) {
        const int j = j_lo + idx, kb = j * 64;
        if (idx + 1 < NT) SLOAD(j + 1);
        if (HASV && late && idx > 0) { SBAR(); VF8 vf; pv_read0(vf, vb0 + vprev); pv_tile(o, vb0 + vprev, pa0, pa1, pa2, pa3, vf); SBAR(); }
        f32x16 p0, p1; qkt(p0, p1, K_lds + kof, r32, hi, qr);
        VF8 vfe; if (HASV && !late) { SBAR(); pv_read0(vfe, vb0 + vof); SBAR(); }
#if EXP_QKT2
        asm volatile("" : "+v"(p0), "+v"(p1)); SBAR(); qkt(p0, p1, K_lds + kof, r32, hi, qr);
#endif
        if (MODE == M_C1 || MODE == M_C2) { const int nmax1 = ((t - 31) >> 4) + 1; mask_range(p0, p1, kb + 4 * hi, (unsigned)(nmax1 > 0 ? nmax1 : 0)); }
        else if (MODE == M_S) { if (j == Tq) mask_range(p0, p1, kb + 4 * hi, (unsigned)(t + 1));
                                else { const unsigned w_ = (j >> 5) == 0 ? sel.x : (j >> 5) == 1 ? sel.y : (j >> 5) == 2 ? sel.z : sel.w; mask_row(p0, p1, ((w_ >> (j & 31)) & 1u) != 0u); } }
        else { if (j == Tq || j + 8 <= Tq) mask_range(p0, p1, kb + 4 * hi - (t - 511), 512u); }
        if (MODE == M_C1) { const float pmax = rowmax32(p0, p1); const float mn = fmaxf(m_reg, pmax); const float alpha = __builtin_amdgcn_exp2f((m_reg - mn) * C2); m_reg = mn;
            const float mnL = -mn * C2;
#pragma unroll
            for (int r = 0; r < 16; ++r) { p0[r] = __builtin_amdgcn_exp2f(fmaf(p0[r], C2, mnL)); p1[r] = __builtin_amdgcn_exp2f(fmaf(p1[r], C2, mnL)); }
            l_reg = l_reg * alpha + rowsum32(p0, p1); }
        else if (MODE == M_C2) { const float mnL = -m_reg * C2;
#pragma unroll
            for (int r = 0; r < 16; ++r) { p0[r] = __builtin_amdgcn_exp2f(fmaf(p0[r], C2, mnL)) * invl; p1[r] = __builtin_amdgcn_exp2f(fmaf(p1[r], C2, mnL)) * invl; }
            if (do_imp) { LAS unsigned* imp = (LAS unsigned*)(lds + L_IMP) + ((wid & 1) * 32 + r32) * IMP_LD + 16 * j + hi;
#pragma unroll
                for (int k = 0; k < 4; ++k) {
                    { const float e_ = p0[4 * k + 3], a_ = 2.f * (p0[4 * k] + p0[4 * k + 1] + p0[4 * k + 2]) + e_;
                      LADD(imp + 2 * k, (unsigned)(a_ * 67108864.f + 0.5f)); LADD(imp + 2 * k + 1, (unsigned)(e_ * 67108864.f + 0.5f)); }
                    { const float e_ = p1[4 * k + 3], a_ = 2.f * (p1[4 * k] + p1[4 * k + 1] + p1[4 * k + 2]) + e_;
                      LADD(imp + 8 + 2 * k, (unsigned)(a_ * 67108864.f + 0.5f)); LADD(imp + 8 + 2 * k + 1, (unsigned)(e_ * 67108864.f + 0.5f)); } } }
            pack_p(p0, p1, pa0, pa1, pa2, pa3); }
        else { const float pmax = rowmax32(p0, p1); float mn, alpha;
            if (__builtin_expect(__all((pmax - m_reg) * SCALE <= THR), 1)) { mn = m_reg; alpha = 1.f; }
            else { mn = fmaxf(m_reg, pmax); alpha = __builtin_amdgcn_exp2f((m_reg - mn) * C2); m_reg = mn; }
            const float mnL = -mn * C2;
#pragma unroll
            for (int r = 0; r < 16; ++r) { p0[r] = __builtin_amdgcn_exp2f(fmaf(p0[r], C2, mnL)); p1[r] = __builtin_amdgcn_exp2f(fmaf(p1[r], C2, mnL)); }
            l_reg = l_reg * alpha + rowsum32(p0, p1);
            pack_p(p0, p1, pa0, pa1, pa2, pa3);
            if (__any(alpha < 1.f)) { if (hi == 0) al_l[r32] = alpha; asm volatile("s_waitcnt lgkmcnt(0)" ::: "memory");
#pragma unroll
                for (int d_ = 0; d_ < 4; ++d_)
#pragma unroll
                    for (int r = 0; r < 16; ++r) o[d_][r] *= al_l[crow(r, hi)]; } }
        if (HASV && !late) { SBAR(); pv_tile(o, vb0 + vof, pa0, pa1, pa2, pa3, vfe); }
        const int kn = kof ^ SHM_K, vn = (vof == 2 * SHM_V) ? 0 : vof + SHM_V;
        if (idx + 1 < NT) { SWRITE(kn, vn); }
        __syncthreads();
        vprev = vof; kof = kn; vof = vn;
    }
    if (HASV) { if (late) { SBAR(); VF8 vf; pv_read0(vf, vb0 + vprev); pv_tile(o, vb0 + vprev, pa0, pa1, pa2, pa3, vf); } __syncthreads(); }
    st.m = m_reg; st.l = l_reg;
#undef SLOAD
#undef SWRITE
#undef st_k0
#undef st_k1
#undef st_v0
#undef st_v1
}

typedef int v8i __attribute__((ext_vector_type(8)));
struct Stage8 { u32x4 k, v; };
constexpr int SHM8 = 8192;
constexpr float THR8 = 0.5f;
__device__ __forceinline__ f32x16 mfma8(v8i a, v8i b, f32x16 c) { return __builtin_amdgcn_mfma_scale_f32_32x32x64_f8f6f4(a, b, c, 0, 0, 0, 0x7F7F7F7F, 0, 0x7F7F7F7F); }
__device__ __forceinline__ int k8_off(int key, int c) { return key * 128 + ((c ^ ((key >> 1) & 7)) << 4); }
__device__ __forceinline__ int v8_off(int d, int c) { return d * 64 + ((c ^ ((d >> 2) & 3)) << 4); }
__device__ __forceinline__ void stage_load8(Stage8& sg, const unsigned char* K8h, const unsigned char* V8Th, int j) {
    const int tid = otid();
    sg.k = *(const u32x4*)(K8h + (size_t)(64 * j + (tid >> 3)) * 512 + (tid & 7) * 16); sg.v = *(const u32x4*)(V8Th + (size_t)j * 8192 + tid * 16);
}
__device__ __forceinline__ v8i ld_v8i(const LAS unsigned char* a, const LAS unsigned char* b) { const u32x4 x = *(const LAS u32x4*)a, y = *(const LAS u32x4*)b; return (v8i){(int)x.x, (int)x.y, (int)x.z, (int)x.w, (int)y.x, (int)y.y, (int)y.z, (int)y.w}; }
template <int MODE>
__device__ __forceinline__ void attn_pass8(LAS unsigned char* lds, const unsigned char* K8h, const unsigned char* V8Th, int j_lo, int j_hi, const v8i* qf, int t, int Tq, const u32x4 sel,
                                           RowState& st, f32x16* o, f32x16& ol, Stage8& sg0) {
    const int tid = otid(), wid = __builtin_amdgcn_readfirstlane(tid >> 6), lane = tid & 63, r32 = lane & 31, hi = lane >> 5;
    LAS unsigned char* V_lds = lds + L_V; LAS unsigned char* K_lds = lds + L_K;
    LAS float* wsf = (LAS float*)(lds + L_WS) + wid * 64; LAS float* al_l = wsf + 32;
    const int kws = k8_off(tid >> 3, tid & 7), vws = v8_off(tid >> 2, tid & 3);
    const int NT = j_hi - j_lo;
    float m_reg = st.m;
#define SWRITE8(SG, kof, vof) do { *(LAS u32x4*)(K_lds + (kof) + kws) = (SG).k; *(LAS u32x4*)(V_lds + (vof) + vws) = (SG).v; } while (0)
    const bool late = wid >= 4;
    v8i pa; Stage8 sg1;
    const v8i ones = {0x38383838, 0x38383838, 0x38383838, 0x38383838, 0x38383838, 0x38383838, 0x38383838, 0x38383838};
    SWRITE8(sg0, 0, 0);
    __syncthreads();
    if (NT > 1) stage_load8(sg1, K8h, V8Th, j_lo + 1);
    int kof = 0, vof = 0, vprev = 0;
#define PV8(vo) do { const LAS unsigned char* vb_ = V_lds + (vo);                                                                      \
        _Pragma("unroll") for (int d0 = 0; d0 < 4; ++d0) { const int d_ = d0 * 32 + r32;                                               \
            o[d0] = mfma8(pa, ld_v8i(vb_ + v8_off(d_, 2 * hi), vb_ + v8_off(d_, 2 * hi + 1)), o[d0]); }                                \
        ol = mfma8(pa, ones, ol); } while (0)
#define TILE8(idx, SGL, SGW) do { const int j = j_lo + (idx), kb = j * 64;                                                               \
        if ((idx) + 2 < NT) stage_load8(SGL, K8h, V8Th, j + 2);                                                                        \
        if (late && (idx) > 0) { SBAR(); PV8(vprev); SBAR(); }                                                                         \
        f32x16 p0 = f32x16{}, p1 = f32x16{};                                                                                           \
        { const LAS unsigned char* kb_ = K_lds + kof;                                                                                  \
          _Pragma("unroll") for (int ks = 0; ks < 2; ++ks) {                                                                           \
              p0 = mfma8(ld_v8i(kb_ + k8_off(r32, 4 * ks + 2 * hi), kb_ + k8_off(r32, 4 * ks + 2 * hi + 1)), qf[ks], p0);               \
              p1 = mfma8(ld_v8i(kb_ + k8_off(32 + r32, 4 * ks + 2 * hi), kb_ + k8_off(32 + r32, 4 * ks + 2 * hi + 1)), qf[ks], p1); } } \
        bool rowkeep = true;                                                                                                           \
        if (MODE == M_S) { if (j == Tq) mask_range(p0, p1, kb + 4 * hi, (unsigned)(t + 1));                                             \
                           else { const unsigned w_ = (j >> 5) == 0 ? sel.x : (j >> 5) == 1 ? sel.y : (j >> 5) == 2 ? sel.z : sel.w; rowkeep = ((w_ >> (j & 31)) & 1u) != 0u; } } \
        else { if (j == Tq || j + 8 <= Tq) mask_range(p0, p1, kb + 4 * hi - (t - 511), 512u); }                                          \
        { float pmax = rowmax32(p0, p1); if (MODE == M_S) pmax = rowkeep ? pmax : -__builtin_inff(); float mn, alpha;                  \
          if (__builtin_expect(__all((pmax - m_reg) * SCALE <= THR8), 1)) { mn = m_reg; alpha = 1.f; }                                 \
          else { mn = fmaxf(m_reg, pmax); alpha = __builtin_amdgcn_exp2f((m_reg - mn) * C2); m_reg = mn; }                             \
          float mnL = 8.0f - mn * C2;                                                                                                  \
          if (MODE == M_S) mnL = rowkeep ? mnL : -__builtin_inff();                                                                    \
          _Pragma("unroll") for (int r = 0; r < 16; ++r) { p0[r] = __builtin_amdgcn_exp2f(fmaf(p0[r], C2, mnL)); p1[r] = __builtin_amdgcn_exp2f(fmaf(p1[r], C2, mnL)); } \
          _Pragma("unroll") for (int q = 0; q < 4; ++q) { pa[q] = (int)cvt4_fp8(p0[4 * q], p0[4 * q + 1], p0[4 * q + 2], p0[4 * q + 3]); pa[4 + q] = (int)cvt4_fp8(p1[4 * q], p1[4 * q + 1], p1[4 * q + 2], p1[4 * q + 3]); } \
          if (__any(alpha < 1.f)) { if (hi == 0) al_l[r32] = alpha; asm volatile("s_waitcnt lgkmcnt(0)" ::: "memory");                 \
              _Pragma("unroll") for (int r = 0; r < 16; ++r) { const float a_ = al_l[crow(r, hi)]; o[0][r] *= a_; o[1][r] *= a_; o[2][r] *= a_; o[3][r] *= a_; ol[r] *= a_; } } } \
        if (!late) { SBAR(); PV8(vof); }                                                                                               \
        const int kn = kof ^ SHM8, vn = (vof == 2 * SHM8) ? 0 : vof + SHM8;                                                            \
        if ((idx) + 1 < NT) { SWRITE8(SGW, kn, vn); }                                                                                  \
        __syncthreads();                                                                                                               \
        vprev = vof; kof = kn; vof = vn; } while (0)
    int idx = 0;
    for (; idx + 1 < NT; idx += 2) { TILE8(idx, sg0, sg1); TILE8(idx + 1, sg1, sg0); }
    if (idx < NT) TILE8(idx, sg0, sg1);
    if (late) { SBAR(); PV8(vprev); }
    __syncthreads();
    st.m = m_reg;
#undef TILE8
#undef PV8
#undef SWRITE8
}

template <int MODE, bool USE_OL>
__device__ __forceinline__ void branch_out(LAS unsigned char* lds, const f32x16* o, float rowscale, bf16_t* onsa_w, const bf16_t* gn_w, const f32x16 ol) {
    const int tid = otid(), wid = __builtin_amdgcn_readfirstlane(tid >> 6), lane = tid & 63, r32 = lane & 31, hi = lane >> 5;
    LAS float* li_l = (LAS float*)(lds + L_WS) + wid * 64;
    if (hi == 0) li_l[r32] = rowscale; asm volatile("s_waitcnt lgkmcnt(0)" ::: "memory");
    LAS unsigned* stg = (LAS unsigned*)(lds + wid * 8192);
#pragma unroll
    for (int r = 0; r < 16; ++r) { const int orow = crow(r, hi); float sc = li_l[orow]; if (USE_OL) sc = ol[r] > 0.f ? sc * __builtin_amdgcn_rcpf(ol[r]) : 0.f;
#pragma unroll
        for (int d0 = 0; d0 < 4; ++d0) { const float v = o[d0][r] * sc; const float vn = dpp_x1f(v);
            if ((r32 & 1) == 0) stg[orow * 64 + d0 * 16 + (r32 >> 1)] = cvtpk(v, vn); } }
    asm volatile("s_waitcnt lgkmcnt(0)" ::: "memory");
    u32x4 val[8], prev[8], gq[8];
#pragma unroll
    for (int i = 0; i < 8; ++i) val[i] = *(const LAS u32x4*)(stg + (i * 4 + (lane >> 4)) * 64 + (lane & 15) * 4);
    int rb = lane >> 4; asm volatile("" : "+v"(rb));
    bf16_t* gp_ = onsa_w + (size_t)rb * 2048 + (lane & 15) * 8; const bf16_t* gg_ = gn_w + (size_t)rb * 2048 + (lane & 15) * 8;
    if (MODE >= 1) {
#pragma unroll
        for (int i = 0; i < 8; ++i) prev[i] = *(const u32x4*)(gp_ + (size_t)i * 4 * 2048); }
    if (MODE == 2) {
#pragma unroll
        for (int i = 0; i < 8; ++i) gq[i] = *(const u32x4*)(gg_ + (size_t)i * 4 * 2048); }
#pragma unroll
    for (int i = 0; i < 8; ++i) { u32x4 w = val[i];
        if (MODE >= 1) { f32x4 a0, a1, b0, b1; unpack8(val[i], a0, a1); unpack8(prev[i], b0, b1); a0 = a0 + b0; a1 = a1 + b1;
            if (MODE == 2) { f32x4 g0, g1; unpack8(gq[i], g0, g1); a0 = a0 * g0; a1 = a1 * g1; }
            w = pack8(a0, a1); }
        *(u32x4*)(gp_ + (size_t)i * 4 * 2048) = w; }
    __syncthreads();
}

__device__ __forceinline__ void attn_unit(LAS unsigned char* lds, unsigned char* ws, int h, int Tq) {
    const int tid = otid(), wid = __builtin_amdgcn_readfirstlane(tid >> 6), lane = tid & 63, r32 = lane & 31, hi = lane >> 5;
    const int g = wid >> 1, tl = (wid & 1) * 32 + r32, t = Tq * 64 + tl, hq = 4 * h + g;
    const bf16_t* Q = (const bf16_t*)(ws + WS_Q); const bf16_t* GBR = (const bf16_t*)(ws + WS_GBR);
    bf16_t* onsa_w = (bf16_t*)(ws + WS_ONSA) + (size_t)(Tq * 64 + (wid & 1) * 32) * 2048 + hq * 128; const bf16_t* gn_w = (const bf16_t*)(ws + WS_GN) + (size_t)(Tq * 64 + (wid & 1) * 32) * 2048 + hq * 128;
    bf16x8 qr[8];
#pragma unroll
    for (int d0 = 0; d0 < 8; ++d0) qr[d0] = *(const bf16x8*)(Q + (size_t)t * 2048 + hq * 128 + d0 * 16 + hi * 8);
    const float g_c = bf2f(GBR[(size_t)t * 256 + hq * 3 + 0]), g_s = bf2f(GBR[(size_t)t * 256 + hq * 3 + 1]), g_w = bf2f(GBR[(size_t)t * 256 + hq * 3 + 2]);
    const bool big = Tq >= 16;
    LAS unsigned* IMP = (LAS unsigned*)(lds + L_IMP);
    if (big) { for (int i = tid; i < 64 * IMP_LD; i += 512) IMP[i] = 0u; }
    const u32x4 nosel = {0u, 0u, 0u, 0u};
    f32x16 o[4]; Stage sg;
    {
        const bf16_t* Kc = (const bf16_t*)(ws + WS_KC) + (size_t)h * 512 * 128; const bf16_t* Vc = (const bf16_t*)(ws + WS_VC) + (size_t)h * 512 * 128;
        const int ntc = ((4 * Tq + 2) >> 6) + 1;
        RowState stc{-1e30f, 0.f};
        stage_load(sg, Kc, Vc, 128, 0, false);
        attn_pass<M_C1>(lds, Kc, Vc, 128, 0, ntc, qr, t, Tq, nosel, stc, 0.f, o, false, sg);
        stage_load(sg, Kc, Vc, 128, 0, true);
        const float invl = stc.l > 0.f ? 1.0f / stc.l : 0.f;
#pragma unroll
        for (int d = 0; d < 4; ++d) o[d] = f32x16{};
        attn_pass<M_C2>(lds, Kc, Vc, 128, 0, ntc, qr, t, Tq, nosel, stc, invl, o, big, sg);
        branch_out<0, false>(lds, o, g_c, onsa_w, gn_w, f32x16{});
    }
    {
        LAS unsigned short* SELM = (LAS unsigned short*)(lds + L_SELM);
        int tok = tid >> 3, sub = tid & 7; asm volatile("" : "+v"(tok), "+v"(sub));
        unsigned bits = 0u;
        if (big) {
            unsigned kv[16];
#pragma unroll
            for (int e = 0; e < 16; ++e) { const int j = sub * 16 + e; const unsigned v = IMP[tok * IMP_LD + j]; kv[e] = (j >= 1 && j <= Tq - 2) ? v + 1u : 0u; }
            for (int round = 0; round < 13; ++round) {
                unsigned bv = kv[0]; int bj = 0;
#pragma unroll
                for (int e = 1; e < 16; ++e) { const bool gt = kv[e] > bv; bv = gt ? kv[e] : bv; bj = gt ? e : bj; }
                bj += sub * 16;
#pragma unroll
                for (int st_ = 0; st_ < 3; ++st_) { const unsigned ov = st_ == 0 ? dpp_x1(bv) : st_ == 1 ? dpp_x2(bv) : dpp_m8(bv); const int oj = (int)(st_ == 0 ? dpp_x1((unsigned)bj) : st_ == 1 ? dpp_x2((unsigned)bj) : dpp_m8((unsigned)bj));
                    const bool take = (ov > bv) || (ov == bv && oj < bj); bv = take ? ov : bv; bj = take ? oj : bj; }
                const int we = (bv != 0u && (bj >> 4) == sub) ? (bj & 15) : -1;
#pragma unroll
                for (int e = 0; e < 16; ++e) { const bool hit = (we == e); bits |= hit ? (1u << e) : 0u; kv[e] = hit ? 0u : kv[e]; }
            }
#pragma unroll
            for (int e = 0; e < 16; ++e) { const int j = sub * 16 + e; if (j == 0 || j == Tq - 1 || j == Tq) bits |= 1u << e; }
        } else {
#pragma unroll
            for (int e = 0; e < 16; ++e) { const int j = sub * 16 + e; if (j <= Tq) bits |= 1u << e; }
        }
        SELM[tok * 8 + sub] = (unsigned short)bits;
        __syncthreads();
    }
    const u32x4 sel = *(const LAS u32x4*)(lds + L_SELM + tl * 16);
    v8i qf[2];
    { const unsigned char* q8 = ws + WS_Q8 + (size_t)t * 2048 + hq * 128 + 32 * hi;
#pragma unroll
      for (int ks = 0; ks < 2; ++ks) { const u32x4 x = *(const u32x4*)(q8 + 64 * ks), y = *(const u32x4*)(q8 + 64 * ks + 16); qf[ks] = (v8i){(int)x.x, (int)x.y, (int)x.z, (int)x.w, (int)y.x, (int)y.y, (int)y.z, (int)y.w}; } }
    const unsigned char* K8S = ws + WS_K8S + h * 128; const unsigned char* V8TS = ws + WS_V8TS + (size_t)h * 128 * 8192;
    const unsigned char* K8W = ws + WS_K8W + h * 128; const unsigned char* V8TW = ws + WS_V8TW + (size_t)h * 128 * 8192;
    Stage8 s8;
    {
        RowState sts{-1e30f, 0.f};
#pragma unroll
        for (int d = 0; d < 4; ++d) o[d] = f32x16{};
        f32x16 ol = f32x16{};
        stage_load8(s8, K8S, V8TS, 0);
        attn_pass8<M_S>(lds, K8S, V8TS, 0, Tq + 1, qf, t, Tq, sel, sts, o, ol, s8);
        stage_load8(s8, K8W, V8TW, Tq >= 8 ? Tq - 8 : 0);
        branch_out<1, true>(lds, o, g_s, onsa_w, gn_w, ol);
    }
    {
        RowState stw{-1e30f, 0.f};
#pragma unroll
        for (int d = 0; d < 4; ++d) o[d] = f32x16{};
        f32x16 ol = f32x16{};
        attn_pass8<M_W>(lds, K8W, V8TW, Tq >= 8 ? Tq - 8 : 0, Tq + 1, qf, t, Tq, sel, stw, o, ol, s8);
        branch_out<2, true>(lds, o, g_w, onsa_w, gn_w, ol);
    }
}
#undef KSWZ
#undef SBAR
}

constexpr int NPHASE = 8;
__global__ void __launch_bounds__(NWAVES * 64, 2) mega_fwd(Args args) {
    extern __shared__ __attribute__((aligned(16))) unsigned char lds[];
    Frame F;
    F.lds = (LAS unsigned char*)lds;
    F.tid = threadIdx.x; F.lane = F.tid & 63; F.wave = __builtin_amdgcn_readfirstlane(F.tid >> 6);
    F.G = gridDim.x; { const int bx = blockIdx.x; F.vcu = (F.G % 8 == 0) ? (bx % 8) * (F.G / 8) + bx / 8 : bx; }
    volatile LAS unsigned* MISC = (volatile LAS unsigned*)(F.lds + MISC_OFF);
    unsigned char* ws = args.ws;
    for (int u = F.tid; u < (LDS_BYTES - LDSCTL_OFF) / 4; u += NWAVES * 64) ((LAS unsigned*)(F.lds + LDSCTL_OFF))[u] = 0u;
    __syncthreads();
    XcdBarrier bar; bar.bar = (unsigned*)(ws + WS_CTL) + CW_BAR; bar.x = 0; bar.st = nullptr;
#if !N_LAUNCHES_PER_PHASE
    bar = xcd_barrier_post((unsigned*)(ws + WS_CTL) + CW_BAR, MISC + 8);
#endif
    const int lo = args.ph_lo, hi = args.ph_hi;
#define IN(k) (lo <= (k) && (k) < hi && (F.tid = otid(), F.lane = F.tid & 63, true))
#define SEAM(k) do { if (IN(k) && IN((k) + 1)) xcd_barrier(bar); } while (0)
    bf16_t* const GM = (bf16_t*)args.out;

    for (int rep_ = 0; rep_ < (DUP_PHASE == 0 ? 2 : 1); ++rep_) if (IN(0)) { if (rep_) xcd_barrier(bar); p0_prologue(F, args); } SEAM(0);
    for (int rep_ = 0; rep_ < (DUP_PHASE == 1 ? 2 : 1); ++rep_) if (IN(1)) { if (rep_) xcd_barrier(bar);
        pg8::Gemm g{(const bf16_t*)(ws + WS_H), (const bf16_t*)(ws + WS_WCAT), 2048, 2048, 2048};
        pg8::StaticOrder So; So.init(S, NCAT, F.G, (int)blockIdx.x);
        EpiInProj E{ws, GM, args.in[14]};
        pg8::AddrAffine AD{(size_t)256 * 2048 * 2, (size_t)256 * 2048 * 2};
        pg8::gemm_phase<EpiInProj, true>(F.lds, g, So, E, AD);
        { const int nun = (So.nwg + F.G - 1) / F.G, full = So.nwg - (nun - 1) * F.G;
          const int base = full < F.G ? full : 0; if ((int)blockIdx.x >= base) p1_late_weights(F, args, ((int)blockIdx.x - base) * NWAVES + F.wave, (F.G - base) * NWAVES); }
    } SEAM(1);
    for (int rep_ = 0; rep_ < (DUP_PHASE == 2 ? 2 : 1); ++rep_) if (IN(2)) { if (rep_) xcd_barrier(bar);
        pg8::Gemm g{(const bf16_t*)(ws + WS_KCR), (const bf16_t*)(ws + WS_W1KT), 2048, 4096, 4096 / NSPLIT};
        pg8::StaticOrder So; So.init(16 * 256, NSPLIT * 256, F.G, (int)blockIdx.x);
        EpiSlab E{(float*)(ws + WS_SLAB)};
        pg8::AddrCmp AD{(4096 / NSPLIT) / 64};
        pg8::gemm_phase<EpiSlab, false>(F.lds, g, So, E, AD);
        { const int base = F.G > So.nwg ? So.nwg : 0; if ((int)blockIdx.x >= base) { p2_ypool(F, ws, args.in[4], ((int)blockIdx.x - base) * NWAVES + F.wave, (F.G - base) * NWAVES); p2_vt8(F, ws, ((int)blockIdx.x - base) * NWAVES + F.wave, (F.G - base) * NWAVES); } }
        if (blockIdx.x == F.G - 1) { const float* b1p = (const float*)(ws + WS_B1P); float* b1 = (float*)(ws + WS_B1); const int t = F.tid; float s = 0.f;
            for (int c = 0; c < 64; ++c) s += b1p[((t >> 8) * 64 + c) * 256 + (t & 255)];
            b1[t] = s; }
    } SEAM(2);
    for (int rep_ = 0; rep_ < (DUP_PHASE == 3 ? 2 : 1); ++rep_) if (IN(3)) { if (rep_) xcd_barrier(bar);
        p3_compress2(F, ws, (int)blockIdx.x, F.G);
    } SEAM(3);
    for (int rep_ = 0; rep_ < (DUP_PHASE == 5 ? 2 : 1); ++rep_) if (IN(5)) { if (rep_) xcd_barrier(bar);
        for (int p = F.vcu; p < 256; p += F.G) {
#pragma unroll 1
            for (int i = 0; i < 2; ++i) { const int h = p >> 6, x = p & 63; nsa::attn_unit(F.lds, ws, h, i ? x : 127 - x); } }
    } SEAM(5);
    for (int rep_ = 0; rep_ < (DUP_PHASE == 6 ? 2 : 1); ++rep_) if (IN(6)) { if (rep_) xcd_barrier(bar);
        pg8::Gemm ga{(const bf16_t*)(ws + WS_H + 16 * MiB), (const bf16_t*)(ws + WS_WPOT), 1024, 1024, 1024};
        pg8::Gemm gb{(const bf16_t*)(ws + WS_ONSA), (const bf16_t*)(ws + WS_WNOT), 2048, 2048, 2048};
        pg8::StaticOrder So; So.init(S, 2048, F.G, (int)blockIdx.x);
        EpiYaYb E{EpiYa{(bf16_t*)(ws + WS_YAG), GM}, EpiYb{(bf16_t*)(ws + WS_H), (const bf16_t*)(ws + WS_YAG), GM}};
        pg8::gemm_phase2<EpiYaYb>(F.lds, ga, gb, So, E);
    } SEAM(6);
    for (int rep_ = 0; rep_ < (DUP_PHASE == 7 ? 2 : 1); ++rep_) if (IN(7)) { if (rep_) xcd_barrier(bar);
        pg8::Gemm g{(const bf16_t*)(ws + WS_H), (const bf16_t*)(ws + WS_WOT), 2048, 2048, 2048}; pg8::AddrAffine AD{(size_t)256 * 2048 * 2, (size_t)256 * 2048 * 2};
        pg8::StaticOrder So; So.init(S, 2048, F.G, (int)blockIdx.x);
        EpiOut E{args.out, args.in[0], (float*)(ws + WS_SSQ), args.in[16], (unsigned*)(ws + WS_CTL), F.lds};
        pg8::gemm_phase<EpiOut, true>(F.lds, g, So, E, AD);
    }
#undef IN
#undef SEAM
}

extern "C" void kernel_launch(void* const* d_in, const int* in_sizes, int n_in, void* d_out, int out_size, void* d_ws, size_t ws_size, hipStream_t stream) {
    static int grid = 0;
    if (grid == 0) {
        if (n_in != 17 || in_sizes[0] != S * DM || out_size != S * DM || ws_size < WS_END) { fprintf(stderr, "kernel_launch: unexpected shapes (n_in %d, in0 %d, out %d, ws %zu); nothing launched\n", n_in, n_in > 0 ? in_sizes[0] : -1, out_size, ws_size); grid = -1; return; }
        int dev = 0, cus = 0;
        if (hipGetDevice(&dev) != hipSuccess || hipDeviceGetAttribute(&cus, hipDeviceAttributeMultiprocessorCount, dev) != hipSuccess) { fprintf(stderr, "kernel_launch: device query failed\n"); grid = -1; return; }
        if (hipFuncSetAttribute((const void*)mega_fwd, hipFuncAttributeMaxDynamicSharedMemorySize, LDS_BYTES) != hipSuccess) { fprintf(stderr, "kernel_launch: hipFuncSetAttribute failed\n"); grid = -1; return; }
        (void)hipGetLastError();
        grid = cus;
    }
    if (grid < 0) return;
    (void)hipMemsetAsync((char*)d_ws + WS_CTL, 0, CTL_BYTES, stream);
    Args a{};
    for (int i = 0; i < 17; ++i) a.in[i] = (const float*)d_in[i];
    a.out = (float*)d_out; a.ws = (unsigned char*)d_ws;
#if N_LAUNCHES_PER_PHASE
    for (int p = 0; p < NPHASE; ++p) { a.ph_lo = p; a.ph_hi = p + 1; hipLaunchKernelGGL(mega_fwd, dim3(grid), dim3(NWAVES * 64), LDS_BYTES, stream, a); }
#else
    a.ph_lo = 0; a.ph_hi = NPHASE;
    hipLaunchKernelGGL(mega_fwd, dim3(grid), dim3(NWAVES * 64), LDS_BYTES, stream, a);
#endif
}
```

Before: 1.024 ms.

## Run NSA output projection GEMM in FP8 with scaled MFMA

The NSA attention branch now writes its gated output as scaled FP8 into a separate buffer, and the w_nsa_out weight is pre-transposed into FP8 with a fixed scale. The second GEMM in phase 6 switches to the 16x16x128 f8f6f4 scaled MFMA over the byte-sized operands, and its epilogue undoes the combined scale. This halves the operand bytes and raises MFMA throughput for that GEMM. In exchange it loses precision and relies on fixed scales and saturation to stay in FP8 range. FP8 conversions in an existing epilogue are also clamped with saturation.

Result: faster. 997.1 us (-2.6%).

```diff
diff --git a/kernel.hip b/kernel.hip
--- a/kernel.hip
+++ b/kernel.hip
@@ -54,6 +54,8 @@
 constexpr size_t WS_K8S = 198 * MiB, WS_K8W = 202 * MiB;
 constexpr size_t WS_V8S = 206 * MiB, WS_V8W = 210 * MiB;
 constexpr size_t WS_V8TS = 214 * MiB, WS_V8TW = 218 * MiB;
+constexpr size_t WS_ONSA8 = WS_WCAT + 32 * MiB;
+constexpr float   ONSA_SCALE = 64.f, WNO_SCALE = 64.f;
 constexpr size_t WS_Q8   = 266 * MiB;
 constexpr size_t WS_END  = 282 * MiB;
 constexpr int CW_BAR = 4096;
@@ -67,6 +69,7 @@
 #define VM_WAIT() asm volatile("s_waitcnt vmcnt(0)" ::: "memory")
 
 __device__ __forceinline__ unsigned cvtpk(float lo, float hi) { f32x2_t v = {lo, hi}; bf16x2_t b = __builtin_convertvector(v, bf16x2_t); return __builtin_bit_cast(unsigned, b); }
+__device__ __forceinline__ float sat8(float x) { return __builtin_amdgcn_fmed3f(x, -448.f, 448.f); }
 __device__ __forceinline__ unsigned cvt4_fp8(float a, float b, float c, float d) { int w = __builtin_amdgcn_cvt_pk_fp8_f32(a, b, 0, false); return (unsigned)__builtin_amdgcn_cvt_pk_fp8_f32(c, d, w, true); }
 __device__ __forceinline__ float bf2f(unsigned short h) { return __builtin_bit_cast(float, (unsigned)h << 16); }
 __device__ __forceinline__ float bflo(unsigned w) { return __builtin_bit_cast(float, w << 16); }
@@ -258,94 +261,95 @@
 #undef PG8_BAR
 #undef PG8_SCHED
 }
+typedef int v8i_g __attribute__((ext_vector_type(8)));
+typedef int v4i_g __attribute__((ext_vector_type(4)));
 template <class Epi>
 __device__ __forceinline__ void gemm_phase2(LAS unsigned char* lds, const Gemm g0, const Gemm g1, const StaticOrder& S, const Epi& E) {
-    const int tid = otid(), wid = __builtin_amdgcn_readfirstlane(tid >> 6), lane = tid & 63, wr = wid >> 2, wc = wid & 3, fr = lane & 15, fq = lane >> 4;
+    int tid = otid(); const int wid = __builtin_amdgcn_readfirstlane(tid >> 6), lane = tid & 63, wr = wid >> 2, wc = wid & 3, fr = lane & 15, fq = lane >> 4;
 #define PG8_MKOFF(vA, vB, G) do { _Pragma("unroll") for (int i_ = 0; i_ < 2; ++i_) { int R_, C_; stage_rc(tid * 16 + i_ * 8192, R_, C_); const int Rb_ = (R_ & ~31) + perm32(R_ & 31); \
         (vA)[i_] = (unsigned)(R_ * (G).lda + C_) * 2u; (vB)[i_] = (unsigned)(Rb_ * (G).ldb + C_) * 2u; } } while (0)
     const size_t kstep = (size_t)(BK * 2);
-    const size_t hA0 = (size_t)HALF * g0.lda * 2, hB0 = (size_t)HALF * g0.ldb * 2, hA1 = (size_t)HALF * g1.lda * 2, hB1 = (size_t)HALF * g1.ldb * 2;
-    const unsigned ldsw = (unsigned)wid * 1024u;
-    const int aoff = lds_byte(wr * 64 + fr, fq * 8), boff = lds_byte(wc * 32 + fr, fq * 8);
+    const size_t hA0 = (size_t)HALF * g0.lda * 2, hB0 = (size_t)HALF * g0.ldb * 2, hA1 = hA0, hB1 = hB0;
+    unsigned ldsw = (unsigned)wid * 1024u;
+    int aoff = lds_byte(wr * 64 + fr, fq * 8), boff = lds_byte(wc * 32 + fr, fq * 8);
 #define PG8_SA(b, h) (((b) * 2 + (h)) * HTB)
 #define PG8_SB(b, h) ((4 + (b) * 2 + (h)) * HTB)
 #define PG8_STAGE(bufoff, gbase, voff) do { _Pragma("unroll") for (int _i = 0; _i < 2; ++_i) \
         __builtin_amdgcn_global_load_lds((const unsigned*)((const char*)(gbase) + (voff)[_i]), (LAS unsigned*)(lds + (bufoff) + ldsw + _i * 8192), 16, 0, 0); } while (0)
 #define PG8_LDA(dst, b, h) do { _Pragma("unroll") for (int m = 0; m < 4; ++m) _Pragma("unroll") for (int k = 0; k < 2; ++k) dst[m][k] = *(const LAS bf16x8*)(lds + PG8_SA(b, h) + aoff + m * 2048 + k * 1024); } while (0)
 #define PG8_LDB(dst, b, h) do { _Pragma("unroll") for (int n = 0; n < 2; ++n) _Pragma("unroll") for (int k = 0; k < 2; ++k) dst[n][k] = *(const LAS bf16x8*)(lds + PG8_SB(b, h) + boff + n * 2048 + k * 1024); } while (0)
-#define PG8_MMA(ai, bj, At, Bt) do { __builtin_amdgcn_s_setprio(1); _Pragma("unroll") for (int m = 0; m < 4; ++m) _Pragma("unroll") for (int n = 0; n < 2; ++n) _Pragma("unroll") for (int k = 0; k < 2; ++k) \
+#define PG8_LD8(p_) __builtin_shufflevector(*(const LAS v4i_g*)(p_), *(const LAS v4i_g*)((p_) + 1024), 0, 1, 2, 3, 4, 5, 6, 7)
+#define PG8_LDA8(dst, b, h) do { _Pragma("unroll") for (int m = 0; m < 4; ++m) dst[m] = PG8_LD8(lds + PG8_SA(b, h) + aoff + m * 2048); } while (0)
+#define PG8_LDB8(dst, b, h) do { _Pragma("unroll") for (int n = 0; n < 2; ++n) dst[n] = PG8_LD8(lds + PG8_SB(b, h) + boff + n * 2048); } while (0)
+#define PG8_MMA16(ai, bj, At, Bt) do { __builtin_amdgcn_s_setprio(1); _Pragma("unroll") for (int m = 0; m < 4; ++m) _Pragma("unroll") for (int n = 0; n < 2; ++n) _Pragma("unroll") for (int k = 0; k < 2; ++k) \
         acc[ai][bj][m][n] = __builtin_amdgcn_mfma_f32_16x16x32_bf16(Bt[n][k], At[m][k], acc[ai][bj][m][n], 0, 0, 0); __builtin_amdgcn_s_setprio(0); } while (0)
+#define PG8_MMA8(ai, bj, At, Bt) do { __builtin_amdgcn_s_setprio(1); _Pragma("unroll") for (int m = 0; m < 4; ++m) _Pragma("unroll") for (int n = 0; n < 2; ++n) \
+        asm volatile("v_mfma_scale_f32_16x16x128_f8f6f4 %0, %1, %2, %0, %3, %3 op_sel_hi:[0,0,0]" : "+v"(acc[ai][bj][m][n]) : "v"(Bt[n]), "v"(At[m]), "v"(sc8_)); __builtin_amdgcn_s_setprio(0); } while (0)
 #define PG8_WAIT_V(n) asm volatile("s_waitcnt vmcnt(" #n ")" ::: "memory")
 #define PG8_WAIT_L(n) asm volatile("s_waitcnt lgkmcnt(" #n ")" ::: "memory")
 #define PG8_BAR __builtin_amdgcn_s_barrier()
 #define PG8_SCHED __builtin_amdgcn_sched_barrier(0)
-    Unit cur; int kind = 0;
+    Unit cur;
     if (!S.next(0, cur)) return;
     f32x4 acc[2][2][4][2];
-#pragma unroll
-    for (int a = 0; a < 2; ++a)
-#pragma unroll
-        for (int b = 0; b < 2; ++b)
-#pragma unroll
-            for (int m = 0; m < 4; ++m)
-#pragma unroll
-                for (int n = 0; n < 2; ++n) acc[a][b][m][n] = (f32x4){0.f, 0.f, 0.f, 0.f};
+#define PG8_ZERO() do { _Pragma("unroll") for (int a = 0; a < 2; ++a) _Pragma("unroll") for (int b = 0; b < 2; ++b) _Pragma("unroll") for (int m = 0; m < 4; ++m) _Pragma("unroll") for (int n = 0; n < 2; ++n) acc[a][b][m][n] = (f32x4){0.f, 0.f, 0.f, 0.f}; } while (0)
+    PG8_ZERO();
     bf16x8 At[4][2], B0[2][2], B1[2][2];
     const char* cA = (const char*)g0.A + (size_t)cur.pm * (2 * hA0); const char* cB = (const char*)g0.Bt + (size_t)cur.pn * (2 * hB0);
-    unsigned voffA[2], voffB[2]; PG8_MKOFF(voffA, voffB, g0); size_t hA = hA0, hB = hB0;
+    unsigned voffA[2], voffB[2]; PG8_MKOFF(voffA, voffB, g0); const size_t hA = hA0, hB = hB0;
     PG8_STAGE(PG8_SB(0, 0), cB, voffB); PG8_STAGE(PG8_SB(0, 1), cB + hB, voffB); PG8_STAGE(PG8_SA(0, 0), cA, voffA); PG8_STAGE(PG8_SA(0, 1), cA + hA, voffA);
     if (wr == 1) PG8_BAR;
     PG8_WAIT_V(2); PG8_BAR;
     PG8_STAGE(PG8_SB(1, 0), cB + kstep, voffB); PG8_STAGE(PG8_SA(1, 0), cA + kstep, voffA); PG8_STAGE(PG8_SB(1, 1), cB + hB + kstep, voffB);
     PG8_WAIT_V(6); PG8_BAR;
-    for (;;) {
-        const bool has_next = kind == 0;
-        const int nt = (kind == 0 ? g0.K : g1.K) / BK;
-        const char* nA = has_next ? (const char*)g1.A + (size_t)cur.pm * (2 * hA1) : cA; const char* nB = has_next ? (const char*)g1.Bt + (size_t)cur.pn * (2 * hB1) : cB;
-        for (int t = 0; t < nt; t += 2) {
-            const bool last = (t == nt - 2);
-            const char* a1 = cA + (size_t)(t + 1) * kstep;
-            const char* a2 = last ? nA : cA + (size_t)(t + 2) * kstep; const char* b2 = last ? nB : cB + (size_t)(t + 2) * kstep;
-            const char* a3 = a2 + kstep; const char* b3 = b2 + kstep;
-            const bool sw = last && has_next;
-            unsigned voffAn[2] = {voffA[0], voffA[1]}, voffBn[2] = {voffB[0], voffB[1]}; if (sw) PG8_MKOFF(voffAn, voffBn, g1);
-            const size_t hAn = sw ? hA1 : hA, hBn = sw ? hB1 : hB;
-            PG8_LDB(B0, 0, 0); PG8_LDB(B1, 0, 1); PG8_SCHED; PG8_LDA(At, 0, 0); PG8_STAGE(PG8_SA(1, 1), a1 + hA, voffA);
-            PG8_WAIT_V(8); PG8_WAIT_L(0); PG8_BAR; PG8_MMA(0, 0, At, B0); PG8_MMA(0, 1, At, B1); PG8_BAR; PG8_SCHED;
-            PG8_LDA(At, 0, 1); PG8_STAGE(PG8_SB(0, 0), b2, voffBn); PG8_STAGE(PG8_SB(0, 1), b2 + hBn, voffBn); PG8_STAGE(PG8_SA(0, 0), a2, voffAn);
-            PG8_WAIT_V(8); PG8_WAIT_L(0); PG8_BAR; PG8_MMA(1, 0, At, B0); PG8_MMA(1, 1, At, B1); PG8_BAR; PG8_SCHED;
-            PG8_LDB(B0, 1, 0); PG8_LDB(B1, 1, 1); PG8_SCHED; PG8_LDA(At, 1, 0); PG8_STAGE(PG8_SA(0, 1), a2 + hAn, voffAn);
-            PG8_WAIT_V(8); PG8_WAIT_L(0); PG8_BAR; PG8_MMA(0, 0, At, B0); PG8_MMA(0, 1, At, B1); PG8_BAR; PG8_SCHED;
-            PG8_LDA(At, 1, 1); PG8_STAGE(PG8_SB(1, 0), b3, voffBn); PG8_STAGE(PG8_SB(1, 1), b3 + hBn, voffBn); PG8_STAGE(PG8_SA(1, 0), a3, voffAn);
-            PG8_WAIT_V(8); PG8_WAIT_L(0); PG8_BAR; PG8_MMA(1, 0, At, B0); PG8_MMA(1, 1, At, B1); PG8_BAR; PG8_SCHED;
-        }
-        if (wr == 0) PG8_BAR;
-        E(acc, cur, kind, wr, wc, fr, fq);
-        if (!has_next) break;
-#pragma unroll
-        for (int a = 0; a < 2; ++a)
-#pragma unroll
-            for (int b = 0; b < 2; ++b)
-#pragma unroll
-                for (int m = 0; m < 4; ++m)
-#pragma unroll
-                    for (int n = 0; n < 2; ++n) acc[a][b][m][n] = (f32x4){0.f, 0.f, 0.f, 0.f};
-        cA = nA; cB = nB; kind = 1; PG8_MKOFF(voffA, voffB, g1); hA = hA1; hB = hB1;
-        if (wr == 1) PG8_BAR;
-    }
+#define PG8_KLOOP(MMA, LDA_, LDB_, At, B0, B1, NT, HASNEXT) do { const int nt = (NT);                                                                            \
+        const char* nA = (HASNEXT) ? (const char*)g1.A + (size_t)cur.pm * (2 * hA1) : cA; const char* nB = (HASNEXT) ? (const char*)g1.Bt + (size_t)cur.pn * (2 * hB1) : cB; \
+        for (int t = 0; t < nt; t += 2) {                                                                                              \
+            const bool last = (t == nt - 2);                                                                                           \
+            const char* a1 = cA + (size_t)(t + 1) * kstep;                                                                             \
+            const char* a2 = last ? nA : cA + (size_t)(t + 2) * kstep; const char* b2 = last ? nB : cB + (size_t)(t + 2) * kstep;       \
+            const char* a3 = a2 + kstep; const char* b3 = b2 + kstep;                                                                  \
+            LDB_(B0, 0, 0); LDB_(B1, 0, 1); PG8_SCHED; LDA_(At, 0, 0); PG8_STAGE(PG8_SA(1, 1), a1 + hA, voffA);                \
+            PG8_WAIT_V(8); PG8_WAIT_L(0); PG8_BAR; MMA(0, 0, At, B0); MMA(0, 1, At, B1); PG8_BAR; PG8_SCHED;                            \
+            LDA_(At, 0, 1); PG8_STAGE(PG8_SB(0, 0), b2, voffB); PG8_STAGE(PG8_SB(0, 1), b2 + hB, voffB); PG8_STAGE(PG8_SA(0, 0), a2, voffA); \
+            PG8_WAIT_V(8); PG8_WAIT_L(0); PG8_BAR; MMA(1, 0, At, B0); MMA(1, 1, At, B1); PG8_BAR; PG8_SCHED;                            \
+            LDB_(B0, 1, 0); LDB_(B1, 1, 1); PG8_SCHED; LDA_(At, 1, 0); PG8_STAGE(PG8_SA(0, 1), a2 + hA, voffA);              \
+            PG8_WAIT_V(8); PG8_WAIT_L(0); PG8_BAR; MMA(0, 0, At, B0); MMA(0, 1, At, B1); PG8_BAR; PG8_SCHED;                            \
+            LDA_(At, 1, 1); PG8_STAGE(PG8_SB(1, 0), b3, voffB); PG8_STAGE(PG8_SB(1, 1), b3 + hB, voffB); PG8_STAGE(PG8_SA(1, 0), a3, voffA); \
+            PG8_WAIT_V(8); PG8_WAIT_L(0); PG8_BAR; MMA(1, 0, At, B0); MMA(1, 1, At, B1); PG8_BAR; PG8_SCHED;                            \
+        }                                                                                                                              \
+        if (HASNEXT) { cA = nA; cB = nB; } } while (0)
+    PG8_KLOOP(PG8_MMA16, PG8_LDA, PG8_LDB, At, B0, B1, g0.K / BK, true);
+    if (wr == 0) PG8_BAR;
+    E(acc, cur, 0, wr, wc, fr, fq);
+    PG8_ZERO();
+    { tid = otid(); const int l2 = tid & 63, w2 = __builtin_amdgcn_readfirstlane(tid >> 6);
+      ldsw = (unsigned)w2 * 1024u; aoff = lds_byte((w2 >> 2) * 64 + (l2 & 15), (l2 >> 4) * 8); boff = lds_byte((w2 & 3) * 32 + (l2 & 15), (l2 >> 4) * 8); PG8_MKOFF(voffA, voffB, g1); }
+    if (wr == 1) PG8_BAR;
+    { v8i_g At8[4], B08[2], B18[2]; const int sc8_ = 0x7F7F7F7F;
+      PG8_KLOOP(PG8_MMA8, PG8_LDA8, PG8_LDB8, At8, B08, B18, g1.K / BK, false); }
+    asm volatile("s_nop 15\n\ts_nop 7" ::: "memory");
+    if (wr == 0) PG8_BAR;
+    E(acc, cur, 1, wr, wc, fr, fq);
     PG8_WAIT_V(0);
     PG8_BAR;
+#undef PG8_KLOOP
+#undef PG8_ZERO
+#undef PG8_MMA16
+#undef PG8_MMA8
 #undef PG8_SA
 #undef PG8_SB
 #undef PG8_STAGE
 #undef PG8_LDA
 #undef PG8_LDB
-#undef PG8_MMA
 #undef PG8_WAIT_V
 #undef PG8_WAIT_L
 #undef PG8_BAR
 #undef PG8_SCHED
 #undef PG8_MKOFF
+#undef PG8_LD8
+#undef PG8_LDA8
+#undef PG8_LDB8
 }
 }
 
@@ -391,7 +395,7 @@
                         v0 = o0; v1 = o1;
                     }
                     if (dst) *(u32x4*)(rowp + bj * bjs) = pack8(v0, v1);
-                    if (dst8) { u32x2 w8; w8.x = cvt4_fp8(v0[0], v0[1], v0[2], v0[3]); w8.y = cvt4_fp8(v1[0], v1[1], v1[2], v1[3]); *(u32x2*)(dst8 + (size_t)row * ldc + col0 + bj * 128) = w8; }
+                    if (dst8) { u32x2 w8; w8.x = cvt4_fp8(sat8(v0[0]), sat8(v0[1]), sat8(v0[2]), sat8(v0[3])); w8.y = cvt4_fp8(sat8(v1[0]), sat8(v1[1]), sat8(v1[2]), sat8(v1[3])); *(u32x2*)(dst8 + (size_t)row * ldc + col0 + bj * 128) = w8; }
                 }
             }
     }
@@ -406,11 +410,12 @@
             for (int m = 0; m < 4; ++m) { int ro_ = ai * 128 + m * 16; asm volatile("" : "+v"(ro_)); const size_t r = (size_t)(row0 + ro_);
 #pragma unroll
                 for (int bj = 0; bj < 2; ++bj) { f32x4 g0, g1; unpack8(*(const u32x4*)(gm + r * 4096 + col0 + bj * 128), g0, g1);
-                    *(u32x4*)(yag + r * 2048 + col0 + bj * 128) = pack8(acc[ai][bj][m][0] * g0, acc[ai][bj][m][1] * g1); } }
+                    *(u32x4*)(yag + r * 2048 + col0 + bj * 128) = pack8(acc[ai][bj][m][0] * g0, acc[ai][bj][m][1] * g1); }
+                if (m & 1) asm volatile("" ::: "memory"); }
     }
 };
 struct EpiYb {
-    bf16_t* merged; const bf16_t* yag; const bf16_t* gm;
+    bf16_t* merged; const bf16_t* yag; const bf16_t* gm; float ascale;
     __device__ __forceinline__ void operator()(const Acc& acc, const pg8::Unit& u, int wr, int wc, int fr, int fq) const {
         const int row0 = u.pm * 256 + wr * 64 + fr, col0 = u.pn * 256 + wc * 32 + 8 * fq;
 #pragma unroll
@@ -420,7 +425,8 @@
 #pragma unroll
                 for (int bj = 0; bj < 2; ++bj) { f32x4 g0, g1, y0, y1; unpack8(*(const u32x4*)(gm + r * 4096 + 2048 + col0 + bj * 128), g0, g1);
                     unpack8(*(const u32x4*)(yag + r * 2048 + col0 + bj * 128), y0, y1);
-                    *(u32x4*)(merged + r * 2048 + col0 + bj * 128) = pack8(y0 + acc[ai][bj][m][0] * g0, y1 + acc[ai][bj][m][1] * g1); } }
+                    *(u32x4*)(merged + r * 2048 + col0 + bj * 128) = pack8(y0 + acc[ai][bj][m][0] * ascale * g0, y1 + acc[ai][bj][m][1] * ascale * g1); }
+                if (m & 1) asm volatile("" ::: "memory"); }
     }
 };
 struct EpiYaYb {
@@ -489,7 +495,7 @@
 struct Frame { LAS unsigned char* lds; int tid, lane, wave, vcu, G; };
 
 __device__ __forceinline__ int ropeperm(int d) { return d < 64 ? 2 * d : 2 * (d - 64) + 1; }
-__device__ __forceinline__ void transpose_item(const float* W, int ldw, int Nvalid, bf16_t* WT, int ldt, int row_off, bool perm, LAS float* scr, int kb, int nb, int lane) {
+__device__ __forceinline__ void transpose_item(const float* W, int ldw, int Nvalid, bf16_t* WT, int ldt, int row_off, bool perm, LAS float* scr, int kb, int nb, int lane, float f8scale = 0.f) {
     const int k0 = 64 * kb, n0 = 32 * nb, cq = lane & 7, rb = lane >> 3; const bool ok = n0 + cq * 4 < Nvalid;
     f32x4 v[8];
 #pragma unroll
@@ -501,7 +507,10 @@
     for (int j = 0; j < 4; ++j) { const int idx = lane + 64 * j, n = idx >> 3, c = idx & 7; const LAS float* s = scr + (8 * c) * 32 + ((((n >> 2) ^ c) << 2) | (n & 3));
         u32x4 o; o.x = cvtpk(s[0 * 32], s[1 * 32]); o.y = cvtpk(s[2 * 32], s[3 * 32]); o.z = cvtpk(s[4 * 32], s[5 * 32]); o.w = cvtpk(s[6 * 32], s[7 * 32]);
         const int ng = n0 + n;
-        if (ng < Nvalid) { const int dr = perm ? ((ng & ~127) | ropeperm(ng & 127)) : ng; *(GAS u32x4*)(WT + (size_t)(row_off + dr) * ldt + k0 + 8 * c) = o; } }
+        if (ng < Nvalid) { const int dr = perm ? ((ng & ~127) | ropeperm(ng & 127)) : ng;
+            if (f8scale > 0.f) { u32x2 o8; o8.x = cvt4_fp8(sat8(s[0 * 32] * f8scale), sat8(s[1 * 32] * f8scale), sat8(s[2 * 32] * f8scale), sat8(s[3 * 32] * f8scale)); o8.y = cvt4_fp8(sat8(s[4 * 32] * f8scale), sat8(s[5 * 32] * f8scale), sat8(s[6 * 32] * f8scale), sat8(s[7 * 32] * f8scale));
+                *(GAS u32x2*)((unsigned char*)WT + (size_t)(row_off + dr) * ldt + k0 + 8 * c) = o8; }
+            else *(GAS u32x4*)(WT + (size_t)(row_off + dr) * ldt + k0 + 8 * c) = o; } }
     LDS_WAIT(); asm volatile("" ::: "memory");
 }
 
@@ -586,7 +595,7 @@
         if (r < I_W2) { transpose_item(a.in[7], 128, 128, (bf16_t*)(ws + WS_W2KT), 256, 0, true, scr, r / 4, r % 4, lane); continue; } r -= I_W2;
         if (r < I_W2) { transpose_item(a.in[10], 128, 128, (bf16_t*)(ws + WS_W2VT), 256, 0, false, scr, r / 4, r % 4, lane); continue; } r -= I_W2;
         if (r < I_PO) { transpose_item(a.in[11], 2048, 2048, (bf16_t*)(ws + WS_WPOT), 1024, 0, false, scr, r / 64, r % 64, lane); continue; } r -= I_PO;
-        if (r < I_NO) { transpose_item(a.in[12], 2048, 2048, (bf16_t*)(ws + WS_WNOT), 2048, 0, false, scr, r / 64, r % 64, lane); continue; } r -= I_NO;
+        if (r < I_NO) { transpose_item(a.in[12], 2048, 2048, (bf16_t*)(ws + WS_WNOT), 2048, 0, false, scr, r / 64, r % 64, lane, WNO_SCALE); continue; } r -= I_NO;
         transpose_item(a.in[15], 2048, 2048, (bf16_t*)(ws + WS_WOT), 2048, 0, false, scr, r / 64, r % 64, lane);
     }
 }
@@ -935,7 +944,7 @@
 }
 
 template <int MODE, bool USE_OL>
-__device__ __forceinline__ void branch_out(LAS unsigned char* lds, const f32x16* o, float rowscale, bf16_t* onsa_w, const bf16_t* gn_w, const f32x16 ol) {
+__device__ __forceinline__ void branch_out(LAS unsigned char* lds, const f32x16* o, float rowscale, bf16_t* onsa_w, const bf16_t* gn_w, const f32x16 ol, unsigned char* onsa8_w = nullptr) {
     const int tid = otid(), wid = __builtin_amdgcn_readfirstlane(tid >> 6), lane = tid & 63, r32 = lane & 31, hi = lane >> 5;
     LAS float* li_l = (LAS float*)(lds + L_WS) + wid * 64;
     if (hi == 0) li_l[r32] = rowscale; asm volatile("s_waitcnt lgkmcnt(0)" ::: "memory");
@@ -951,6 +960,7 @@
     for (int i = 0; i < 8; ++i) val[i] = *(const LAS u32x4*)(stg + (i * 4 + (lane >> 4)) * 64 + (lane & 15) * 4);
     int rb = lane >> 4; asm volatile("" : "+v"(rb));
     bf16_t* gp_ = onsa_w + (size_t)rb * 2048 + (lane & 15) * 8; const bf16_t* gg_ = gn_w + (size_t)rb * 2048 + (lane & 15) * 8;
+    unsigned char* o8_ = onsa8_w + (size_t)rb * 2048 + (lane & 15) * 8;
     if (MODE >= 1) {
 #pragma unroll
         for (int i = 0; i < 8; ++i) prev[i] = *(const u32x4*)(gp_ + (size_t)i * 4 * 2048); }
@@ -962,7 +972,9 @@
         if (MODE >= 1) { f32x4 a0, a1, b0, b1; unpack8(val[i], a0, a1); unpack8(prev[i], b0, b1); a0 = a0 + b0; a1 = a1 + b1;
             if (MODE == 2) { f32x4 g0, g1; unpack8(gq[i], g0, g1); a0 = a0 * g0; a1 = a1 * g1; }
             w = pack8(a0, a1); }
-        *(u32x4*)(gp_ + (size_t)i * 4 * 2048) = w; }
+        if (MODE == 2) { f32x4 a0, a1; unpack8(w, a0, a1); u32x2 w8; w8.x = cvt4_fp8(sat8(a0[0] * ONSA_SCALE), sat8(a0[1] * ONSA_SCALE), sat8(a0[2] * ONSA_SCALE), sat8(a0[3] * ONSA_SCALE));
+            w8.y = cvt4_fp8(sat8(a1[0] * ONSA_SCALE), sat8(a1[1] * ONSA_SCALE), sat8(a1[2] * ONSA_SCALE), sat8(a1[3] * ONSA_SCALE)); *(u32x2*)(o8_ + (size_t)i * 4 * 2048) = w8; }
+        else *(u32x4*)(gp_ + (size_t)i * 4 * 2048) = w; }
     __syncthreads();
 }
 
@@ -1046,7 +1058,7 @@
         for (int d = 0; d < 4; ++d) o[d] = f32x16{};
         f32x16 ol = f32x16{};
         attn_pass8<M_W>(lds, K8W, V8TW, Tq >= 8 ? Tq - 8 : 0, Tq + 1, qf, t, Tq, sel, stw, o, ol, s8);
-        branch_out<2, true>(lds, o, g_w, onsa_w, gn_w, ol);
+        branch_out<2, true>(lds, o, g_w, onsa_w, gn_w, ol, ws + WS_ONSA8 + (size_t)(Tq * 64 + (wid & 1) * 32) * 2048 + hq * 128);
     }
 }
 #undef KSWZ
@@ -1104,9 +1116,9 @@
     } SEAM(5);
     for (int rep_ = 0; rep_ < (DUP_PHASE == 6 ? 2 : 1); ++rep_) if (IN(6)) { if (rep_) xcd_barrier(bar);
         pg8::Gemm ga{(const bf16_t*)(ws + WS_H + 16 * MiB), (const bf16_t*)(ws + WS_WPOT), 1024, 1024, 1024};
-        pg8::Gemm gb{(const bf16_t*)(ws + WS_ONSA), (const bf16_t*)(ws + WS_WNOT), 2048, 2048, 2048};
+        pg8::Gemm gb{(const bf16_t*)(ws + WS_ONSA8), (const bf16_t*)(ws + WS_WNOT), 1024, 1024, 1024};
         pg8::StaticOrder So; So.init(S, 2048, F.G, (int)blockIdx.x);
-        EpiYaYb E{EpiYa{(bf16_t*)(ws + WS_YAG), GM}, EpiYb{(bf16_t*)(ws + WS_H), (const bf16_t*)(ws + WS_YAG), GM}};
+        EpiYaYb E{EpiYa{(bf16_t*)(ws + WS_YAG), GM}, EpiYb{(bf16_t*)(ws + WS_H), (const bf16_t*)(ws + WS_YAG), GM, 1.0f / (ONSA_SCALE * WNO_SCALE)}};
         pg8::gemm_phase2<EpiYaYb>(F.lds, ga, gb, So, E);
     } SEAM(6);
     for (int rep_ = 0; rep_ < (DUP_PHASE == 7 ? 2 : 1); ++rep_) if (IN(7)) { if (rep_) xcd_barrier(bar);
```
